# Performance work log

Measured on AMD Instinct MI355X. Metric: run time of the kernel, lower is better.

## Reference

```python
"""One inference step (1 layer) of a hybrid diffusion / flow-matching trunk with parallel head groups.

Each layer is a single sandwich-normalised, adaLN-modulated mixer sub-layer. One combined input projection
feeds two parallel head groups that read the same normalised input:
  * group A: differential attention (8 heads, two softmax maps per head, learned lambda, per-head RMS subln),
    2-D axial rotary on latent queries/keys, context keys carry no position;
  * group B: bidirectional RG-LRU (8 block-diagonal gate blocks, centred width-4 depthwise conv,
    separate gates/decays per direction, forward + backward states summed).
Each group's output is multiplied by its own SiLU gate path, then both are concatenated into one output projection.
Context tokens (modulated by c_ctx) read only context; latent tokens (modulated by c) read all context + all latents.

Inputs:
  x_prompt  (BATCH, SEQ, D_MODEL)           context tokens of new requests (group i)
  x_sample  (DEC_BATCH, DEC_SEQ, D_MODEL)   noisy latent grid tokens (group ii), row = t // GRID_W, col = t % GRID_W
  cache_k   (DEC_BATCH, DEPTH, PAST_LEN, N_ATT_HEADS, 2*DIFF_HEAD_DIM)   cached context keys [k1 | k2]
  cache_v   (DEC_BATCH, DEPTH, PAST_LEN, N_ATT_HEADS, V_HEAD_DIM)       cached context values
  state_lru (DEC_BATCH, DEPTH, 2, D_LRU)    final context RG-LRU states [forward, backward]
  c         (DEC_BATCH, D_MODEL)            conditioning vector of the latent requests
  c_ctx     (D_MODEL,)                      learned constant conditioning vector for context tokens
  + layer weights (stacked along a leading DEPTH axis)
Returns the tuple (y_prompt, y_sample, new_k, new_v, new_state_lru):
  y_prompt      (BATCH, SEQ, D_MODEL)
  y_sample      (DEC_BATCH, DEC_SEQ, D_MODEL)
  new_k         (BATCH, DEPTH, SEQ, N_ATT_HEADS, 2*DIFF_HEAD_DIM)
  new_v         (BATCH, DEPTH, SEQ, N_ATT_HEADS, V_HEAD_DIM)
  new_state_lru (BATCH, DEPTH, 2, D_LRU)
"""
import math
import jax, jax.numpy as jnp
from jax import lax

D_MODEL = 1024
BATCH = 16
SEQ = 256
DEPTH = 1
DEC_BATCH = 4
DEC_SEQ = 4096
PAST_LEN = 512

GRID_W = 64
N_ATT_HEADS = 8
DIFF_HEAD_DIM = 64
V_HEAD_DIM = 2 * DIFF_HEAD_DIM
QK_WIDTH = N_ATT_HEADS * 2 * DIFF_HEAD_DIM
D_ATT = N_ATT_HEADS * V_HEAD_DIM
D_LRU = 1024
N_LRU_BLOCKS = 8
LRU_BLOCK = D_LRU // N_LRU_BLOCKS
CONV_WIDTH = 4
LRU_C = 8.0
D_MIX = D_ATT + D_LRU
SPLITS = (QK_WIDTH, 2 * QK_WIDTH, 2 * QK_WIDTH + D_ATT, 2 * QK_WIDTH + 2 * D_ATT, 2 * QK_WIDTH + 2 * D_ATT + D_LRU)
D_IN_TOTAL = 2 * QK_WIDTH + 2 * D_ATT + 2 * D_LRU
ROPE_BASE = 10000.0
Q_BLOCK = 128
EPS = 1e-6


def rms_norm(x, g):
    xf = x.astype(jnp.float32)
    y = xf * lax.rsqrt(jnp.mean(xf * xf, axis=-1, keepdims=True) + EPS)
    return (y * g.astype(jnp.float32)).astype(x.dtype)


def modulation(cond, w_ada, b_ada):
    m = jax.nn.silu(cond) @ w_ada + b_ada
    shift, scale, gate = jnp.split(m, 3, axis=-1)
    return shift, scale, gate


def axial_rope(t):
    T = t.shape[1]
    rows = T // GRID_W
    row = jnp.repeat(jnp.arange(rows, dtype=jnp.float32), GRID_W)
    col = jnp.tile(jnp.arange(GRID_W, dtype=jnp.float32), rows)
    half = DIFF_HEAD_DIM // 2
    nf = half // 2
    inv = ROPE_BASE ** (-jnp.arange(nf, dtype=jnp.float32) * 2.0 / half)

    def rot(x, pos):
        ang = pos[:, None] * inv[None, :]
        cos = jnp.cos(ang)[None, :, None, None, :]
        sin = jnp.sin(ang)[None, :, None, None, :]
        xf = x.astype(jnp.float32)
        x1, x2 = xf[..., :nf], xf[..., nf:]
        return jnp.concatenate([x1 * cos - x2 * sin, x1 * sin + x2 * cos], axis=-1).astype(x.dtype)

    return jnp.concatenate([rot(t[..., :half], row), rot(t[..., half:], col)], axis=-1)


def diff_attention(q, k, v, lam):
    B, S, H, _, d = q.shape
    nb = S // Q_BLOCK
    scale = 1.0 / math.sqrt(d)
    qb = q.reshape(B, nb, Q_BLOCK, H, 2, d).transpose(1, 0, 2, 3, 4, 5)

    def one_block(qblk):
        s = jnp.einsum('bqhmd,bkhmd->bhmqk', qblk, k).astype(jnp.float32) * scale
        p = jax.nn.softmax(s, axis=-1)
        a = p[:, :, 0] - lam * p[:, :, 1]
        return jnp.einsum('bhqk,bkhe->bqhe', a.astype(v.dtype), v)

    o = lax.map(one_block, qb)
    return o.transpose(1, 0, 2, 3, 4).reshape(B, S, H, v.shape[-1])


def centred_conv(x, w, b):
    T = x.shape[1]
    left = (CONV_WIDTH - 1) // 2
    right = CONV_WIDTH - 1 - left
    xp = jnp.pad(x, ((0, 0), (left, right), (0, 0)))
    y = b
    for j in range(CONV_WIDTH):
        y = y + xp[:, j:j + T] * w[j]
    return y


def lru_coeffs(x, w_r, b_r, w_i, b_i, lam):
    B, T, D = x.shape
    xr = x.reshape(B, T, N_LRU_BLOCKS, LRU_BLOCK)
    r = jax.nn.sigmoid(jnp.einsum('btnc,ncd->btnd', xr, w_r).reshape(B, T, D) + b_r)
    i = jax.nn.sigmoid(jnp.einsum('btnc,ncd->btnd', xr, w_i).reshape(B, T, D) + b_i)
    log_a = -LRU_C * r.astype(jnp.float32) * jax.nn.softplus(-lam.astype(jnp.float32))
    a = jnp.exp(log_a)
    mult = jnp.sqrt(-jnp.expm1(2.0 * log_a))
    return a, mult * (i * x).astype(jnp.float32)


def linear_scan(a, b, h0, reverse):
    def comb(l, r):
        al, bl = l
        ar, br = r
        return al * ar, ar * bl + br
    A, Bc = lax.associative_scan(comb, (a, b), axis=1, reverse=reverse)
    return Bc + A * h0.astype(jnp.float32)[:, None, :]


def sublayer(x, shift, scale, gate, ctx_k, ctx_v, h0_f, h0_b, use_rope, layer,
             g_pre, w_in, lq1, lk1, lq2, lk2, g_subln, conv_w, conv_b,
             w_r, b_r, w_i, b_i, lru_lam, w_out, g_post):
    B, T, _ = x.shape
    h = rms_norm(x, g_pre) * (1.0 + scale) + shift
    p = h @ w_in
    q, k, v, g_att, x_lru, g_lru = jnp.split(p, SPLITS, axis=-1)
    q = q.reshape(B, T, N_ATT_HEADS, 2, DIFF_HEAD_DIM)
    k = k.reshape(B, T, N_ATT_HEADS, 2, DIFF_HEAD_DIM)
    v = v.reshape(B, T, N_ATT_HEADS, V_HEAD_DIM)
    if use_rope:
        q = axial_rope(q)
        k = axial_rope(k)
    if ctx_k is None:
        k_all, v_all = k, v
    else:
        k_all = jnp.concatenate([ctx_k, k], axis=1)
        v_all = jnp.concatenate([ctx_v, v], axis=1)
    lam_init = 0.8 - 0.6 * math.exp(-0.3 * layer)
    lam = (jnp.exp(jnp.sum(lq1.astype(jnp.float32) * lk1.astype(jnp.float32)))
           - jnp.exp(jnp.sum(lq2.astype(jnp.float32) * lk2.astype(jnp.float32))) + lam_init)
    o = diff_attention(q, k_all, v_all, lam)
    att = (rms_norm(o, g_subln) * (1.0 - lam_init)).reshape(B, T, D_ATT) * jax.nn.silu(g_att)
    u = centred_conv(x_lru, conv_w, conv_b)
    a_f, b_f = lru_coeffs(u, w_r[0], b_r[0], w_i[0], b_i[0], lru_lam[0])
    a_b, b_b = lru_coeffs(u, w_r[1], b_r[1], w_i[1], b_i[1], lru_lam[1])
    hf = linear_scan(a_f, b_f, h0_f, False)
    hb = linear_scan(a_b, b_b, h0_b, True)
    lru = (hf + hb).astype(x.dtype) * jax.nn.silu(g_lru)
    out = jnp.concatenate([att, lru], axis=-1) @ w_out
    x_new = x + gate * rms_norm(out, g_post)
    k_flat = k.reshape(B, T, N_ATT_HEADS, 2 * DIFF_HEAD_DIM)
    state = jnp.stack([hf[:, -1], hb[:, 0]], axis=1).astype(x.dtype)
    return x_new, k_flat, v, state


def setup_inputs(seed: int = 0) -> dict:
    key = jax.random.key(seed)
    ks = jax.random.split(key, 32)
    f32 = jnp.float32
    nrm = lambda k, s, sc: jax.random.normal(k, s, f32) * sc
    a0 = jax.random.uniform(ks[20], (DEPTH, 2, D_LRU), f32, 0.9, 0.999)
    s0 = a0 ** (1.0 / LRU_C)
    return {
        "x_prompt": nrm(ks[0], (BATCH, SEQ, D_MODEL), 1.0),
        "x_sample": nrm(ks[1], (DEC_BATCH, DEC_SEQ, D_MODEL), 1.0),
        "cache_k": nrm(ks[2], (DEC_BATCH, DEPTH, PAST_LEN, N_ATT_HEADS, 2 * DIFF_HEAD_DIM), 1.0),
        "cache_v": nrm(ks[3], (DEC_BATCH, DEPTH, PAST_LEN, N_ATT_HEADS, V_HEAD_DIM), 1.0),
        "state_lru": nrm(ks[4], (DEC_BATCH, DEPTH, 2, D_LRU), 0.5),
        "c": nrm(ks[5], (DEC_BATCH, D_MODEL), 1.0),
        "c_ctx": nrm(ks[6], (D_MODEL,), 1.0),
        "w_ada": nrm(ks[7], (DEPTH, D_MODEL, 3 * D_MODEL), 0.5 * D_MODEL ** -0.5),
        "b_ada": nrm(ks[8], (DEPTH, 3 * D_MODEL), 0.02),
        "g_pre": 1.0 + nrm(ks[9], (DEPTH, D_MODEL), 0.02),
        "w_in": nrm(ks[10], (DEPTH, D_MODEL, D_IN_TOTAL), D_MODEL ** -0.5),
        "lambda_q1": nrm(ks[11], (DEPTH, DIFF_HEAD_DIM), 0.1),
        "lambda_k1": nrm(ks[12], (DEPTH, DIFF_HEAD_DIM), 0.1),
        "lambda_q2": nrm(ks[13], (DEPTH, DIFF_HEAD_DIM), 0.1),
        "lambda_k2": nrm(ks[14], (DEPTH, DIFF_HEAD_DIM), 0.1),
        "g_subln": 1.0 + nrm(ks[15], (DEPTH, V_HEAD_DIM), 0.02),
        "conv_w": nrm(ks[16], (DEPTH, CONV_WIDTH, D_LRU), CONV_WIDTH ** -0.5),
        "conv_b": nrm(ks[17], (DEPTH, D_LRU), 0.02),
        "w_rgate": nrm(ks[18], (DEPTH, 2, N_LRU_BLOCKS, LRU_BLOCK, LRU_BLOCK), LRU_BLOCK ** -0.5),
        "b_rgate": nrm(ks[19], (DEPTH, 2, D_LRU), 0.02),
        "w_igate": nrm(ks[21], (DEPTH, 2, N_LRU_BLOCKS, LRU_BLOCK, LRU_BLOCK), LRU_BLOCK ** -0.5),
        "b_igate": nrm(ks[22], (DEPTH, 2, D_LRU), 0.02),
        "lru_lambda": jnp.log(s0) - jnp.log1p(-s0),
        "w_out": nrm(ks[23], (DEPTH, D_MIX, D_MODEL), D_MIX ** -0.5),
        "g_post": 1.0 + nrm(ks[24], (DEPTH, D_MODEL), 0.02),
    }


def reference(x_prompt, x_sample, cache_k, cache_v, state_lru, c, c_ctx, w_ada, b_ada, g_pre, w_in,
              lambda_q1, lambda_k1, lambda_q2, lambda_k2, g_subln, conv_w, conv_b,
              w_rgate, b_rgate, w_igate, b_igate, lru_lambda, w_out, g_post):
    y_p = x_prompt
    y_s = x_sample
    Bp = x_prompt.shape[0]
    Bd, Kc = cache_k.shape[0], cache_k.shape[2]
    zeros = jnp.zeros((Bp, D_LRU), jnp.float32)
    new_ks, new_vs, new_sts = [], [], []
    for l in range(DEPTH):
        w = (g_pre[l], w_in[l], lambda_q1[l], lambda_k1[l], lambda_q2[l], lambda_k2[l], g_subln[l],
             conv_w[l], conv_b[l], w_rgate[l], b_rgate[l], w_igate[l], b_igate[l], lru_lambda[l],
             w_out[l], g_post[l])
        sh, sc, gt = modulation(c_ctx, w_ada[l], b_ada[l])
        y_p, k_l, v_l, st_l = sublayer(y_p, sh, sc, gt, None, None, zeros, zeros, False, l, *w)
        new_ks.append(k_l)
        new_vs.append(v_l)
        new_sts.append(st_l)
        sh, sc, gt = modulation(c[:, None, :], w_ada[l], b_ada[l])
        ctx_k = cache_k[:, l].reshape(Bd, Kc, N_ATT_HEADS, 2, DIFF_HEAD_DIM)
        y_s, _, _, _ = sublayer(y_s, sh, sc, gt, ctx_k, cache_v[:, l], state_lru[:, l, 0], state_lru[:, l, 1],
                                True, l, *w)
    new_k = jnp.stack(new_ks, axis=1)
    new_v = jnp.stack(new_vs, axis=1)
    new_state_lru = jnp.stack(new_sts, axis=1)
    return (y_p, y_s, new_k, new_v, new_state_lru)
```

## Files before the change

### kernel.hip

```cpp
#include <hip/hip_runtime.h>
#include <cstdio>
#include <cstdint>

#ifndef MULTI_LAUNCH
#define MULTI_LAUNCH 0
#endif

#define DI __device__ __forceinline__
typedef unsigned short bf16_t;
typedef short bf16x8 __attribute__((ext_vector_type(8)));
typedef float f32x16 __attribute__((ext_vector_type(16)));
typedef float f32x4 __attribute__((ext_vector_type(4)));
typedef float f32x2 __attribute__((ext_vector_type(2)));
typedef unsigned u32x4 __attribute__((ext_vector_type(4)));
typedef unsigned u32x2 __attribute__((ext_vector_type(2)));
typedef __bf16 bf16x2_t __attribute__((ext_vector_type(2)));
#define MFMA32(a, b, c) __builtin_amdgcn_mfma_f32_32x32x16_bf16((a), (b), (c), 0, 0, 0)

constexpr int NTOK = 20480, NCTX = 4096, NTHR = 512, NWAVE = 8;
constexpr float EPSF = 1e-6f;
constexpr int OUT_NK = 20971520, OUT_NV = 25165824, OUT_ST = 29360128;

struct Params {
  const float *x_prompt, *x_sample, *cache_k, *cache_v, *state_lru, *c, *c_ctx, *w_ada, *b_ada, *g_pre, *w_in;
  const float *lq1, *lk1, *lq2, *lk2, *g_subln, *conv_w, *conv_b, *w_rgate, *b_rgate, *w_igate, *b_igate, *lru_lambda, *w_out, *g_post;
  float* out;
  float* mod;
  bf16_t* winT;
  bf16_t* woutT;
  bf16_t* wgT;
  bf16_t* h;
  bf16_t* q;
  bf16_t* Kc;
  bf16_t* Ks;
  bf16_t* Vtc;
  bf16_t* Vts;
  bf16_t* gatt;
  bf16_t* xlru;
  bf16_t* glru;
  float* agg;
  float* carry;
  float* o2;
  unsigned* bar;
  int phase_lo, phase_hi;
};

DI int lane_id() { return (int)__builtin_amdgcn_mbcnt_hi(~0u, __builtin_amdgcn_mbcnt_lo(~0u, 0u)); }
#define TID_DECL int lane_v_ = lane_id(); asm volatile("" : "+v"(lane_v_)); const int lane = lane_v_; const int wave = wv; const int tid = wave * 64 + lane; (void)tid; (void)lane; (void)wave;
DI unsigned pack2(float lo, float hi) { f32x2 v = {lo, hi}; bf16x2_t b = __builtin_convertvector(v, bf16x2_t); return __builtin_bit_cast(unsigned, b); }
DI float bflo(unsigned u) { return __uint_as_float(u << 16); }
DI float bfhi(unsigned u) { return __uint_as_float(u & 0xffff0000u); }
DI float bf1(bf16_t h) { return __uint_as_float(((unsigned)h) << 16); }
DI bf16_t f2bf(float f) { return (bf16_t)(pack2(f, 0.f) & 0xffffu); }
DI float frcp(float x) { return __builtin_amdgcn_rcpf(x); }
DI float siluf(float x) { return x * frcp(1.f + __expf(-x)); }
DI float sigm(float x) { return frcp(1.f + __expf(-x)); }
DI int crow(int reg, int hh) { return (reg & 3) + 8 * (reg >> 2) + 4 * hh; }
typedef unsigned u32x2s __attribute__((ext_vector_type(2)));
DI float xother32(float x, int hh) { const u32x2s t = __builtin_amdgcn_permlane32_swap(__float_as_uint(x), __float_as_uint(x), false, false); return __uint_as_float(hh ? t.x : t.y); }
DI const float* xrow(const Params& p, int tok) { return tok < NCTX ? p.x_prompt + (size_t)tok * 1024 : p.x_sample + (size_t)(tok - NCTX) * 1024; }
DI int modidx(int tok) { return tok < NCTX ? 0 : 1 + ((tok - NCTX) >> 12); }

__shared__ __attribute__((aligned(16))) char lds[131072];

DI void transpose_tile(const float* src, size_t sld, bf16_t* dst, size_t dld, int r0, int c0, float* sm, int wv) {
  const int lx = lane_id(), ly = wv;
#pragma unroll
  for (int i = 0; i < 8; ++i) { const int r = ly + 8 * i; sm[r * 65 + lx] = src[(size_t)(r0 + r) * sld + c0 + lx]; }
  __syncthreads();
  const int rp = lx & 31, cs = lx >> 5;
#pragma unroll
  for (int i = 0; i < 4; ++i) { const int cc = cs + 2 * ly + 16 * i;
    *(unsigned*)(dst + (size_t)(c0 + cc) * dld + r0 + 2 * rp) = pack2(sm[(2 * rp) * 65 + cc], sm[(2 * rp + 1) * 65 + cc]); }
  __syncthreads();
}

DI void mod_unit(const Params& p, int u, int wv) {
  float* sc = (float*)lds;
  float* red = sc + 5120;
  TID_DECL
  for (int i = tid; i < 5120; i += NTHR) { const int mi = i >> 10, k = i & 1023; const float cv = (mi == 0) ? p.c_ctx[k] : p.c[(mi - 1) * 1024 + k]; sc[i] = siluf(cv); }
  __syncthreads();
  const int col = tid & 31, kg = tid >> 5, n = u * 32 + col;
  float a0 = 0.f, a1 = 0.f, a2 = 0.f, a3 = 0.f, a4 = 0.f;
#pragma unroll 8
  for (int k = kg * 64; k < kg * 64 + 64; ++k) {
    const float w = p.w_ada[(size_t)k * 3072 + n];
    a0 += sc[k] * w; a1 += sc[1024 + k] * w; a2 += sc[2048 + k] * w; a3 += sc[3072 + k] * w; a4 += sc[4096 + k] * w;
  }
  red[(kg * 5 + 0) * 32 + col] = a0; red[(kg * 5 + 1) * 32 + col] = a1; red[(kg * 5 + 2) * 32 + col] = a2; red[(kg * 5 + 3) * 32 + col] = a3; red[(kg * 5 + 4) * 32 + col] = a4;
  __syncthreads();
  if (tid < 160) { const int mi = tid >> 5, cc = tid & 31; float s = p.b_ada[u * 32 + cc];
#pragma unroll
    for (int g = 0; g < 16; ++g) s += red[(g * 5 + mi) * 32 + cc];
    p.mod[mi * 3072 + u * 32 + cc] = s; }
  __syncthreads();
}

DI void phase0(const Params& p, int wv) {
  constexpr int NU_MOD = 96, NU_WIN = 1536, NU_WOUT = 512, NU_G = 128, NU_CV = 512, NU_CK = 512;
  constexpr int TOTAL = NU_MOD + NU_WIN + NU_WOUT + NU_G + NU_CV + NU_CK;
  float* sm = (float*)lds;
  for (int u = blockIdx.x; u < TOTAL; u += gridDim.x) {
    int v = u;
    if (v < NU_MOD) { mod_unit(p, v, wv); continue; } v -= NU_MOD;
    if (v < NU_WIN) { const int tr = v / 96, tc = v % 96; transpose_tile(p.w_in, 6144, p.winT, 1024, tr * 64, tc * 64, sm, wv); continue; } v -= NU_WIN;
    if (v < NU_WOUT) { const int tr = v / 16, tc = v % 16; transpose_tile(p.w_out, 1024, p.woutT, 2048, tr * 64, tc * 64, sm, wv); continue; } v -= NU_WOUT;
    if (v < NU_G) { const int mtx = v >> 2, t = v & 3; const int dir = mtx >> 4, gate = (mtx >> 3) & 1, blk = mtx & 7;
      const float* src = (gate ? p.w_igate : p.w_rgate) + (size_t)(dir * 8 + blk) * 16384;
      transpose_tile(src, 128, p.wgT + (size_t)mtx * 16384, 128, (t >> 1) * 64, (t & 1) * 64, sm, wv); continue; } v -= NU_G;
    if (v < NU_CV) { const int bh = v >> 4, t = v & 15; const int b = bh >> 3, hd = bh & 7;
      const float* src = p.cache_v + (size_t)b * 512 * 1024 + hd * 128;
      transpose_tile(src, 1024, p.Vts + (size_t)bh * 128 * 4608, 4608, (t >> 1) * 64, (t & 1) * 64, sm, wv); continue; } v -= NU_CV;
    { const size_t i0 = (size_t)v * 4096 + (wv * 64 + lane_id()) * 8; const size_t b = i0 / (512 * 1024), rem = i0 % (512 * 1024);
      const f32x4 x0 = *(const f32x4*)(p.cache_k + i0), x1 = *(const f32x4*)(p.cache_k + i0 + 4);
      u32x4 w; w.x = pack2(x0[0], x0[1]); w.y = pack2(x0[2], x0[3]); w.z = pack2(x1[0], x1[1]); w.w = pack2(x1[2], x1[3]);
      *(u32x4*)(p.Ks + b * (size_t)4608 * 1024 + rem) = w; }
  }
}

DI void phase1(const Params& p, int wv) {
  TID_DECL
  for (int u = blockIdx.x; u < NTOK / NWAVE; u += gridDim.x) {
    const int tok = u * NWAVE + wave; const float* x = xrow(p, tok); const float* md = p.mod + modidx(tok) * 3072;
    f32x4 xv[4]; float ss = 0.f;
#pragma unroll
    for (int i = 0; i < 4; ++i) { xv[i] = *(const f32x4*)(x + lane * 4 + 256 * i); ss += xv[i][0] * xv[i][0] + xv[i][1] * xv[i][1] + xv[i][2] * xv[i][2] + xv[i][3] * xv[i][3]; }
#pragma unroll
    for (int o = 32; o >= 1; o >>= 1) ss += __shfl_xor(ss, o);
    const float rstd = rsqrtf(ss * (1.f / 1024.f) + EPSF);
#pragma unroll
    for (int i = 0; i < 4; ++i) { const int col = lane * 4 + 256 * i;
      const f32x4 g = *(const f32x4*)(p.g_pre + col), sh = *(const f32x4*)(md + col), scl = *(const f32x4*)(md + 1024 + col);
      float o[4];
#pragma unroll
      for (int j = 0; j < 4; ++j) o[j] = xv[i][j] * rstd * g[j] * (1.f + scl[j]) + sh[j];
      u32x2 w; w.x = pack2(o[0], o[1]); w.y = pack2(o[2], o[3]);
      *(u32x2*)(p.h + (size_t)tok * 1024 + col) = w; }
  }
}

template <int MT> struct GemmRegs { u32x4 a[MT], b[4]; };
template <int MT>
DI void g_load(const bf16_t* A, int lda, const bf16_t* Bt, int ldb, int m0, int n0, int k0, GemmRegs<MT>& g, int tid) {
  const unsigned offa = (unsigned)(((tid >> 3) * lda + (tid & 7) * 8) * 2), offb = (unsigned)(((tid >> 3) * ldb + (tid & 7) * 8) * 2);
  const char* Ab = (const char*)(A + (size_t)m0 * lda + (k0 & 1023));
  const char* Bb = (const char*)(Bt + (size_t)n0 * ldb + k0);
#pragma unroll
  for (int i = 0; i < MT; ++i) g.a[i] = *(const u32x4*)(Ab + (size_t)i * 64 * lda * 2 + offa);
#pragma unroll
  for (int i = 0; i < 4; ++i) g.b[i] = *(const u32x4*)(Bb + (size_t)i * 64 * ldb * 2 + offb);
}
template <int MT>
DI void g_store(char* buf, const GemmRegs<MT>& g, int tid) {
#pragma unroll
  for (int i = 0; i < MT; ++i) { const int id = tid + NTHR * i, row = id >> 3, ch = id & 7; *(u32x4*)(buf + row * 128 + ((ch ^ ((row >> 1) & 7)) << 4)) = g.a[i]; }
#pragma unroll
  for (int i = 0; i < 4; ++i) { const int id = tid + NTHR * i, row = id >> 3, ch = id & 7; *(u32x4*)(buf + MT * 8192 + row * 128 + ((ch ^ ((row >> 1) & 7)) << 4)) = g.b[i]; }
}
template <int MT>
DI void g_compute(const char* buf, f32x16 (&acc)[MT][2], int wr, int wc, int lane, char* nbuf, const GemmRegs<MT>& g, int tid, bool st) {
  const int r = lane & 31, hh = lane >> 5;
#pragma unroll
  for (int ks = 0; ks < 4; ++ks) { const int chunk = 2 * ks + hh; bf16x8 af[MT], bg[2];
#pragma unroll
    for (int mt = 0; mt < MT; ++mt) { const int row = wr * (32 * MT) + mt * 32 + r; af[mt] = *(const bf16x8*)(buf + row * 128 + ((chunk ^ ((row >> 1) & 7)) << 4)); }
#pragma unroll
    for (int nt = 0; nt < 2; ++nt) { const int row = wc * 64 + nt * 32 + r; bg[nt] = *(const bf16x8*)(buf + MT * 8192 + row * 128 + ((chunk ^ ((row >> 1) & 7)) << 4)); }
#pragma unroll
    for (int mt = 0; mt < MT; ++mt)
#pragma unroll
      for (int nt = 0; nt < 2; ++nt) acc[mt][nt] = MFMA32(af[mt], bg[nt], acc[mt][nt]);
    if (st) {
      { const int id = tid + NTHR * ks, row = id >> 3, ch = id & 7; *(u32x4*)(nbuf + MT * 8192 + row * 128 + ((ch ^ ((row >> 1) & 7)) << 4)) = g.b[ks]; }
      if (ks < MT) { const int id = tid + NTHR * ks, row = id >> 3, ch = id & 7; *(u32x4*)(nbuf + row * 128 + ((ch ^ ((row >> 1) & 7)) << 4)) = g.a[ks]; }
    }
  }
}
template <int MT>
DI void gemm_tile(const bf16_t* A, const bf16_t* A2, int lda, const bf16_t* Bt, int ldb, int K, int m0, int n0, f32x16 (&acc)[MT][2], int wv) {
  TID_DECL const int wr = wave >> 2, wc = wave & 3;
  constexpr int STAGE = MT * 8192 + 32768;
  GemmRegs<MT> gA, gB; const int nk = K >> 6;
  auto ldk = [&](int kt, GemmRegs<MT>& g) { const int kc = kt < nk ? kt : nk - 1; g_load<MT>(kc < 16 ? A : A2, lda, Bt, ldb, m0, n0, kc << 6, g, tid); };
  ldk(0, gA); g_store<MT>(lds, gA, tid); ldk(1, gA); ldk(2, gB); __syncthreads();
  __builtin_amdgcn_sched_barrier(0);
#pragma unroll
  for (int mt = 0; mt < MT; ++mt)
#pragma unroll
    for (int nt = 0; nt < 2; ++nt)
#pragma unroll
      for (int i = 0; i < 16; ++i) acc[mt][nt][i] = 0.f;
  for (int kt = 0; kt < nk; kt += 2) {
    g_compute<MT>(lds, acc, wr, wc, lane, lds + STAGE, gA, tid, true);
    ldk(kt + 3, gA);
    __syncthreads();
    g_compute<MT>(lds + STAGE, acc, wr, wc, lane, lds, gB, tid, kt + 2 < nk);
    ldk(kt + 4, gB);
    __syncthreads();
  }
}

DI void phase2(const Params& p, int wv) {
  TID_DECL const int wr = wave >> 2, wc = wave & 3, r = lane & 31, hh = lane >> 5;
  constexpr int NT_N = 24, NT_M = 80;
  const bool xmap = gridDim.x == 256;
  for (int i = 0; i < (xmap ? 8 : (NT_N * NT_M + (int)gridDim.x - 1) / (int)gridDim.x); ++i) {
    const int u = blockIdx.x + i * gridDim.x;
    int tm, tn;
    if (xmap) { const int x = blockIdx.x & 7, j = blockIdx.x >> 3, s = i * 8 + x; if (s >= 60) break; tm = (s / 3) * 4 + (j >> 3); tn = (s % 3) * 8 + (j & 7); }
    else { if (u >= NT_N * NT_M) break; tm = u / NT_N; tn = u % NT_N; }
    const int m0 = tm * 256, n0 = tn * 256;
    f32x16 acc[4][2];
    gemm_tile<4>(p.h, p.h, 1024, p.winT, 1024, 1024, m0, n0, acc, wv);
    const int ctype = n0 >> 10; const bool ctx = m0 < NCTX;
    const int b = ctx ? (m0 >> 8) : ((m0 - NCTX) >> 12);
    int hh_o = hh; asm volatile("" : "+v"(hh_o));
#pragma unroll
    for (int mt = 0; mt < 4; ++mt) {
      const int rowbase = m0 + wr * 128 + mt * 32;
      const int tseq = ctx ? (rowbase & 255) : ((rowbase - NCTX) & 4095);
#pragma unroll
      for (int nt = 0; nt < 2; ++nt) {
        __builtin_amdgcn_sched_barrier(0);
        const int cin = (n0 & 1023) + wc * 64 + nt * 32 + r;
        f32x16 v = acc[mt][nt];
        if (ctype <= 1) {
          if (!ctx) {
            const int i = (lane & 15) + (hh_o & 0); const bool second = (lane & 16) != 0;
            const float inv = __builtin_amdgcn_exp2f(-(float)i * 0.8304820237218405f);
#pragma unroll
            for (int reg = 0; reg < 16; ++reg) {
              const int t = tseq + crow(reg, hh_o);
              const float pos = (nt & 1) ? (float)(t & 63) : (float)(t >> 6);
              const float ang = pos * inv; const float sn = __sinf(ang), cs = __cosf(ang);
              const float x = v[reg]; const float xp = __shfl_xor(x, 16);
              v[reg] = second ? (xp * sn + x * cs) : (x * cs - xp * sn);
            }
          }
          if (ctype == 0) {
#pragma unroll
            for (int reg = 0; reg < 16; ++reg) p.q[(size_t)(rowbase + crow(reg, hh)) * 1024 + cin] = f2bf(v[reg] * 0.18033688011112042f);
          } else {
#pragma unroll
            for (int reg = 0; reg < 16; ++reg) { const int tok = rowbase + crow(reg, hh);
              if (ctx) { p.Kc[(size_t)tok * 1024 + cin] = f2bf(v[reg]); p.out[OUT_NK + (size_t)tok * 1024 + cin] = v[reg]; }
              else { const int t = tseq + crow(reg, hh); p.Ks[((size_t)b * 4608 + 512 + t) * 1024 + cin] = f2bf(v[reg]); } }
          }
        } else if (ctype == 2) {
          const int hd = cin >> 7, e = cin & 127;
          bf16_t* vt = ctx ? p.Vtc + ((size_t)(b * 8 + hd) * 128 + e) * 256 + tseq : p.Vts + ((size_t)(b * 8 + hd) * 128 + e) * 4608 + 512 + tseq;
#pragma unroll
          for (int g = 0; g < 4; ++g) { u32x2 w; w.x = pack2(v[4 * g], v[4 * g + 1]); w.y = pack2(v[4 * g + 2], v[4 * g + 3]); *(u32x2*)(vt + 8 * g + 4 * hh) = w; }
          if (ctx) {
#pragma unroll
            for (int reg = 0; reg < 16; ++reg) p.out[OUT_NV + (size_t)(rowbase + crow(reg, hh)) * 1024 + cin] = v[reg];
          }
        } else {
          bf16_t* dst = (ctype == 3) ? p.gatt : (ctype == 4) ? p.xlru : p.glru;
#pragma unroll
          for (int reg = 0; reg < 16; ++reg) dst[(size_t)(rowbase + crow(reg, hh)) * 1024 + cin] = f2bf(v[reg]);
        }
      }
    }
  }
}

DI float softplusf(float x) { return x > 20.f ? x : log1pf(__expf(x)); }
template <bool PASS2>
DI void lru_unit(const Params& p, int unit, int wv) {
  TID_DECL const int r = lane & 31, hh = lane >> 5;
  const int c2 = unit >> 3, blk = unit & 7; const int tok0 = c2 * 128, ch0 = blk * 128;
  const bool ctx = tok0 < NCTX;
  const int seq_start = ctx ? (tok0 & ~255) : (NCTX + ((tok0 - NCTX) & ~4095)); const int seq_len = ctx ? 256 : 4096;
  const int b = ctx ? (tok0 >> 8) : ((tok0 - NCTX) >> 12);
  char* sU = lds;
  float* sS = (float*)(lds + 32768);
  { const int cc = tid & 15, tg = tid >> 4; const int c8 = ch0 + cc * 8;
    float xin[7][8];
#pragma unroll
    for (int j = 0; j < 7; ++j) { const int tok = tok0 + tg * 4 - 1 + j; const bool ok = tok >= seq_start && tok < seq_start + seq_len;
      u32x4 w = {0u, 0u, 0u, 0u}; if (ok) w = *(const u32x4*)(p.xlru + (size_t)tok * 1024 + c8);
      xin[j][0] = bflo(w.x); xin[j][1] = bfhi(w.x); xin[j][2] = bflo(w.y); xin[j][3] = bfhi(w.y); xin[j][4] = bflo(w.z); xin[j][5] = bfhi(w.z); xin[j][6] = bflo(w.w); xin[j][7] = bfhi(w.w); }
    float cw[4][8], cb[8];
#pragma unroll
    for (int j = 0; j < 4; ++j) { const f32x4 w0 = *(const f32x4*)(p.conv_w + j * 1024 + c8), w1 = *(const f32x4*)(p.conv_w + j * 1024 + c8 + 4);
      cw[j][0] = w0[0]; cw[j][1] = w0[1]; cw[j][2] = w0[2]; cw[j][3] = w0[3]; cw[j][4] = w1[0]; cw[j][5] = w1[1]; cw[j][6] = w1[2]; cw[j][7] = w1[3]; }
    { const f32x4 b0 = *(const f32x4*)(p.conv_b + c8), b1 = *(const f32x4*)(p.conv_b + c8 + 4); cb[0] = b0[0]; cb[1] = b0[1]; cb[2] = b0[2]; cb[3] = b0[3]; cb[4] = b1[0]; cb[5] = b1[1]; cb[6] = b1[2]; cb[7] = b1[3]; }
#pragma unroll
    for (int t = 0; t < 4; ++t) { float uu[8];
#pragma unroll
      for (int e = 0; e < 8; ++e) uu[e] = cb[e] + cw[0][e] * xin[t][e] + cw[1][e] * xin[t + 1][e] + cw[2][e] * xin[t + 2][e] + cw[3][e] * xin[t + 3][e];
      u32x4 w; w.x = pack2(uu[0], uu[1]); w.y = pack2(uu[2], uu[3]); w.z = pack2(uu[4], uu[5]); w.w = pack2(uu[6], uu[7]);
      const int row = tg * 4 + t; *(u32x4*)(sU + row * 256 + ((cc ^ (row & 15)) << 4)) = w; }
  }
  __syncthreads();
  const int cg = wave & 3, th = wave >> 2;
  const int chl = cg * 32 + r, ch = ch0 + chl;
  const int chunk = c2 * 2 + th;
  const int cfirst = seq_start >> 6, clast = (seq_start + seq_len - 64) >> 6;
  float hf[2][16];
#pragma unroll
  for (int dir = 0; dir < 2; ++dir) {
    __builtin_amdgcn_sched_barrier(0);
    f32x16 acc[2][2];
#pragma unroll
    for (int g = 0; g < 2; ++g)
#pragma unroll
      for (int mt = 0; mt < 2; ++mt)
#pragma unroll
        for (int i = 0; i < 16; ++i) acc[g][mt][i] = 0.f;
    const bf16_t* wr_ = p.wgT + ((size_t)((dir * 2 + 0) * 8 + blk) * 128 + chl) * 128;
    const bf16_t* wi_ = p.wgT + ((size_t)((dir * 2 + 1) * 8 + blk) * 128 + chl) * 128;
#pragma unroll
    for (int ks = 0; ks < 8; ++ks) { const int chunkk = 2 * ks + hh;
      const bf16x8 br = *(const bf16x8*)(wr_ + chunkk * 8), bi = *(const bf16x8*)(wi_ + chunkk * 8);
      bf16x8 af[2];
#pragma unroll
      for (int mt = 0; mt < 2; ++mt) { const int row = th * 64 + mt * 32 + r; af[mt] = *(const bf16x8*)(sU + row * 256 + ((chunkk ^ (row & 15)) << 4)); }
#pragma unroll
      for (int mt = 0; mt < 2; ++mt) { acc[0][mt] = MFMA32(af[mt], br, acc[0][mt]); acc[1][mt] = MFMA32(af[mt], bi, acc[1][mt]); }
    }
    __builtin_amdgcn_sched_barrier(0);
    const float brg = p.b_rgate[dir * 1024 + ch], big = p.b_igate[dir * 1024 + ch];
    const float sp8 = -8.f * softplusf(-p.lru_lambda[dir * 1024 + ch]);
#pragma unroll
    for (int mt = 0; mt < 2; ++mt)
#pragma unroll
      for (int reg = 0; reg < 16; ++reg) { const int row = th * 64 + mt * 32 + crow(reg, hh);
        const float rg = sigm(acc[0][mt][reg] + brg), ig = sigm(acc[1][mt][reg] + big);
        const float a = __expf(sp8 * rg);
        const float om = (1.f - a) * (1.f + a);
        const float uv = bf1(*(const bf16_t*)(sU + row * 256 + (((chl >> 3) ^ (row & 15)) << 4) + (chl & 7) * 2));
        acc[0][mt][reg] = a; acc[1][mt][reg] = __builtin_amdgcn_sqrtf(om) * ig * uv; }
    __builtin_amdgcn_sched_barrier(0);
    float GA[8], GB[8], OA[8], OB[8];
#pragma unroll
    for (int mt = 0; mt < 2; ++mt)
#pragma unroll
      for (int g = 0; g < 4; ++g) { const int i = mt * 4 + g;
        const float a0 = acc[0][mt][4 * g], a1 = acc[0][mt][4 * g + 1], a2 = acc[0][mt][4 * g + 2], a3 = acc[0][mt][4 * g + 3];
        const float b0 = acc[1][mt][4 * g], b1 = acc[1][mt][4 * g + 1], b2 = acc[1][mt][4 * g + 2], b3 = acc[1][mt][4 * g + 3];
        GA[i] = (a0 * a1) * (a2 * a3);
        GB[i] = (dir == 0) ? ((b0 * a1 + b1) * a2 + b2) * a3 + b3 : ((b3 * a2 + b2) * a1 + b1) * a0 + b0;
        OA[i] = xother32(GA[i], hh); OB[i] = xother32(GB[i], hh); }
    const bool mefirst = (dir == 0) ? (hh == 0) : (hh == 1);
    float hcar = 0.f;
    if (PASS2) hcar = p.carry[((size_t)dir * 320 + chunk) * 1024 + ch];
    float cin_[8]; float ap = 1.f; float cur = hcar;
#pragma unroll
    for (int ii = 0; ii < 8; ++ii) { const int i = (dir == 0) ? ii : 7 - ii;
      const float fA = mefirst ? GA[i] : OA[i], fB = mefirst ? GB[i] : OB[i], sA_ = mefirst ? OA[i] : GA[i], sB_ = mefirst ? OB[i] : GB[i];
      cin_[i] = mefirst ? cur : (fA * cur + fB);
      cur = sA_ * (fA * cur + fB) + sB_; ap *= fA * sA_; }
    if (!PASS2) { if (hh == 0) { float* ag = p.agg + ((size_t)dir * 320 + chunk) * 2048 + ch; ag[0] = ap; ag[1024] = cur; } }
    else {
#pragma unroll
      for (int mt = 0; mt < 2; ++mt)
#pragma unroll
        for (int g = 0; g < 4; ++g) { const int i = mt * 4 + g; float hv = cin_[i];
          if (dir == 0) {
#pragma unroll
            for (int j = 0; j < 4; ++j) { hv = acc[0][mt][4 * g + j] * hv + acc[1][mt][4 * g + j]; hf[mt][4 * g + j] = hv; }
          } else {
#pragma unroll
            for (int j = 3; j >= 0; --j) { hv = acc[0][mt][4 * g + j] * hv + acc[1][mt][4 * g + j]; hf[mt][4 * g + j] += hv; }
            if (ctx && chunk == cfirst && mt == 0 && g == 0 && hh == 0) p.out[OUT_ST + (size_t)b * 2048 + 1024 + ch] = hv;
          }
        }
      if (dir == 0 && ctx && chunk == clast && hh == 1) p.out[OUT_ST + (size_t)b * 2048 + ch] = hf[1][15];
    }
  }
  if (PASS2) {
#pragma unroll
    for (int mt = 0; mt < 2; ++mt)
#pragma unroll
      for (int reg = 0; reg < 16; ++reg) sS[(th * 64 + mt * 32 + crow(reg, hh)) * 128 + chl] = hf[mt][reg];
    __syncthreads();
    const int cc = tid & 15, tg = tid >> 4;
#pragma unroll
    for (int t = 0; t < 4; ++t) { const int row = tg * 4 + t; const int tok = tok0 + row;
      const f32x4 s0 = *(const f32x4*)(sS + row * 128 + cc * 8), s1 = *(const f32x4*)(sS + row * 128 + cc * 8 + 4);
      const u32x4 gw = *(const u32x4*)(p.glru + (size_t)tok * 1024 + ch0 + cc * 8);
      u32x4 w;
      w.x = pack2(s0[0] * siluf(bflo(gw.x)), s0[1] * siluf(bfhi(gw.x))); w.y = pack2(s0[2] * siluf(bflo(gw.y)), s0[3] * siluf(bfhi(gw.y)));
      w.z = pack2(s1[0] * siluf(bflo(gw.z)), s1[1] * siluf(bfhi(gw.z))); w.w = pack2(s1[2] * siluf(bflo(gw.w)), s1[3] * siluf(bfhi(gw.w)));
      *(u32x4*)(p.glru + (size_t)tok * 1024 + ch0 + cc * 8) = w; }
  }
  __syncthreads();
}

DI void phase_carry(const Params& p, int wv) {
  TID_DECL
  const int g = blockIdx.x * NTHR + tid;
  if (g >= 40960) return;
  const int ch = g & 1023, sq = (g >> 10) % 20, dir = g / 20480;
  const bool ctx = sq < 16;
  const int cfirst = ctx ? sq * 4 : 64 + (sq - 16) * 64, n = ctx ? 4 : 64;
  float h = ctx ? 0.f : p.state_lru[(size_t)(sq - 16) * 2048 + dir * 1024 + ch];
  const float* ag = p.agg + (size_t)dir * 320 * 2048 + ch; float* cy = p.carry + (size_t)dir * 320 * 1024 + ch;
  if (dir == 0) {
#pragma unroll 8
    for (int j = 0; j < n; ++j) { const int c = cfirst + j; const float a = ag[(size_t)c * 2048], b = ag[(size_t)c * 2048 + 1024]; cy[(size_t)c * 1024] = h; h = a * h + b; }
  } else {
#pragma unroll 8
    for (int j = n - 1; j >= 0; --j) { const int c = cfirst + j; const float a = ag[(size_t)c * 2048], b = ag[(size_t)c * 2048 + 1024]; cy[(size_t)c * 1024] = h; h = a * h + b; }
  }
}

DI float lambda_full(const Params& p, int lane) {
  float a = p.lq1[lane] * p.lk1[lane], c = p.lq2[lane] * p.lk2[lane];
#pragma unroll
  for (int o = 32; o >= 1; o >>= 1) { a += __shfl_xor(a, o); c += __shfl_xor(c, o); }
  return __expf(a) - __expf(c) + 0.2f;
}
DI int kperm(int r) { return (r & ~12) | ((r & 4) << 1) | ((r & 8) >> 1); }

typedef unsigned u32x2v __attribute__((ext_vector_type(2)));
DI float xmax32(float x) { const u32x2v t = __builtin_amdgcn_permlane32_swap(__float_as_uint(x), __float_as_uint(x), false, false); return fmaxf(__uint_as_float(t.x), __uint_as_float(t.y)); }
DI float max3f(float a, float b, float c) { float r_; asm("v_max3_f32 %0, %1, %2, %3" : "=v"(r_) : "v"(a), "v"(b), "v"(c)); return r_; }
DI float xsum32(float x) { const u32x2v t = __builtin_amdgcn_permlane32_swap(__float_as_uint(x), __float_as_uint(x), false, false); return __uint_as_float(t.x) + __uint_as_float(t.y); }

DI void attn_item(const Params& p, bool ctx, int b, int hd, int qb, int wv) {
  TID_DECL const int r = lane & 31, hh = lane >> 5;
  const int rg = wave >> 1, m = wave & 1;
  const int Tk = ctx ? 256 : 4608;
  const bf16_t* Kb = (ctx ? p.Kc + (size_t)b * 256 * 1024 : p.Ks + (size_t)b * 4608 * 1024) + hd * 128;
  const bf16_t* Vb = ctx ? p.Vtc + (size_t)(b * 8 + hd) * 128 * 256 : p.Vts + (size_t)(b * 8 + hd) * 128 * 4608;
  const int tokq = (ctx ? b * 256 : NCTX + b * 4096) + qb * 128 + rg * 32 + r;
  bf16x8 qf[4];
#pragma unroll
  for (int ks = 0; ks < 4; ++ks) qf[ks] = *(const bf16x8*)(p.q + (size_t)tokq * 1024 + hd * 128 + m * 64 + ks * 16 + hh * 8);
  f32x16 O[4];
#pragma unroll
  for (int et = 0; et < 4; ++et)
#pragma unroll
    for (int i = 0; i < 16; ++i) O[et][i] = 0.f;
  float mrun, lsum = 0.f;
  const int krow0 = tid >> 4, kch = tid & 15;
  const int vrow0 = tid >> 3, vch = tid & 7;
  struct Stg { u32x4 k[2], v[2]; };
  auto ld_tile = [&](int kt, Stg& g) {
#pragma unroll
    for (int i = 0; i < 2; ++i) {
      g.k[i] = *(const u32x4*)(Kb + (size_t)(kt * 64 + krow0 + 32 * i) * 1024 + kch * 8);
      g.v[i] = *(const u32x4*)(Vb + (size_t)(vrow0 + 64 * i) * Tk + kt * 64 + vch * 8); }
  };
  auto st_tile = [&](char* buf, const Stg& g) {
#pragma unroll
    for (int i = 0; i < 2; ++i) { const int kr_ = krow0 + 32 * i; *(u32x4*)(buf + kr_ * 256 + ((kch ^ (kr_ & 15)) << 4)) = g.k[i];
      const int vr = vrow0 + 64 * i; *(u32x4*)(buf + 16384 + vr * 128 + ((vch ^ ((vr >> 1) & 7)) << 4)) = g.v[i]; }
  };
  const int kr = kperm(r);
#define SB_MEM ((void)0)
  auto compute_S = [&](const char* buf, f32x16 (&s)[2]) {
    bf16x8 kf[2][4];
#pragma unroll
    for (int sub = 0; sub < 2; ++sub) { const int krow = sub * 32 + kr;
#pragma unroll
      for (int ks = 0; ks < 4; ++ks) { const int chunk = m * 8 + 2 * ks + hh; kf[sub][ks] = *(const bf16x8*)(buf + krow * 256 + ((chunk ^ (krow & 15)) << 4)); } }
    SB_MEM;
#pragma unroll
    for (int sub = 0; sub < 2; ++sub)
#pragma unroll
      for (int i = 0; i < 16; ++i) s[sub][i] = 0.f;
#pragma unroll
    for (int ks = 0; ks < 4; ++ks)
#pragma unroll
      for (int sub = 0; sub < 2; ++sub) s[sub] = MFMA32(kf[sub][ks], qf[ks], s[sub]);
    SB_MEM;
  };
  auto rowmax = [&](const f32x16 (&s)[2]) {
    float mx = max3f(s[0][0], s[0][1], s[0][2]);
#pragma unroll
    for (int i = 3; i < 15; i += 2) mx = max3f(mx, s[0][i], s[0][i + 1]);
    mx = max3f(mx, s[0][15], s[1][0]);
#pragma unroll
    for (int i = 1; i < 15; i += 2) mx = max3f(mx, s[1][i], s[1][i + 1]);
    mx = fmaxf(mx, s[1][15]);
    return xmax32(mx);
  };
  auto softmax_pv = [&](const char* buf, const f32x16 (&s)[2]) {
    bf16x8 pf[4]; float ps = 0.f;
#pragma unroll
    for (int sub = 0; sub < 2; ++sub) { float pv[16];
#pragma unroll
      for (int i = 0; i < 16; ++i) { pv[i] = __builtin_amdgcn_exp2f(s[sub][i] - mrun); ps += pv[i]; }
#pragma unroll
      for (int s2 = 0; s2 < 2; ++s2) { u32x4 w; w.x = pack2(pv[8 * s2], pv[8 * s2 + 1]); w.y = pack2(pv[8 * s2 + 2], pv[8 * s2 + 3]); w.z = pack2(pv[8 * s2 + 4], pv[8 * s2 + 5]); w.w = pack2(pv[8 * s2 + 6], pv[8 * s2 + 7]);
        pf[sub * 2 + s2] = __builtin_bit_cast(bf16x8, w); }
    }
    lsum += ps;
    bf16x8 vf[2][4];
#pragma unroll
    for (int et = 0; et < 4; ++et) { const int vr = et * 32 + r; vf[0][et] = *(const bf16x8*)(buf + 16384 + vr * 128 + (((hh) ^ ((vr >> 1) & 7)) << 4)); }
    SB_MEM;
#pragma unroll
    for (int s4 = 0; s4 < 4; ++s4) {
      if (s4 < 3) {
#pragma unroll
        for (int et = 0; et < 4; ++et) { const int vr = et * 32 + r; const int chunk = 2 * (s4 + 1) + hh; vf[(s4 + 1) & 1][et] = *(const bf16x8*)(buf + 16384 + vr * 128 + ((chunk ^ ((vr >> 1) & 7)) << 4)); }
      }
      SB_MEM;
#pragma unroll
      for (int et = 0; et < 4; ++et) O[et] = MFMA32(vf[s4 & 1][et], pf[s4], O[et]);
      SB_MEM;
    }
  };
  const int nkt = Tk >> 6;
  Stg gA, gB;
  ld_tile(0, gA); ld_tile(1, gB); st_tile(lds, gA); st_tile(lds + 32768, gB);
  ld_tile(2, gA); ld_tile(3, gB);
  __syncthreads();
  f32x16 sc[2];
  compute_S(lds, sc);
  mrun = rowmax(sc);
  int o0 = 0, o1 = 32768, o2 = 65536;
  auto step = [&](int kt, Stg& g) {
    st_tile(lds + o2, g);
    { const int kt4 = (kt + 4 < nkt) ? kt + 4 : nkt - 1; ld_tile(kt4, g); }
    f32x16 sn[2];
    compute_S(lds + o1, sn);
    softmax_pv(lds + o0, sc);
    const float mx = rowmax(sn);
    if (__any(mx > mrun + 8.f)) {
      asm volatile("" ::: "memory");
      const float mn = fmaxf(mrun, mx); const float alpha = __builtin_amdgcn_exp2f(mrun - mn); mrun = mn; lsum *= alpha;
#pragma unroll
      for (int et = 0; et < 4; ++et)
#pragma unroll
        for (int i = 0; i < 16; ++i) O[et][i] *= alpha;
    }
#pragma unroll
    for (int sub = 0; sub < 2; ++sub) sc[sub] = sn[sub];
    __syncthreads();
    const int t = o0; o0 = o1; o1 = o2; o2 = t;
  };
  int kt = 0;
  for (; kt + 1 < nkt - 1; kt += 2) { step(kt, gA); step(kt + 1, gB); }
  if (kt < nkt - 1) step(kt, gA);
  softmax_pv(lds + o0, sc);
  __syncthreads();
  const float lam = lambda_full(p, lane);
  const float ltot = xsum32(lsum);
  float* ex = (float*)lds + rg * 4096;
  if (m == 1) { const float i2 = lam / ltot;
#pragma unroll
    for (int et = 0; et < 4; ++et)
#pragma unroll
      for (int i = 0; i < 16; ++i) ex[(et * 32 + crow(i, hh)) * 32 + r] = O[et][i] * i2; }
  __syncthreads();
  if (m == 0) {
    const float i1 = 1.f / ltot; float ss = 0.f;
#pragma unroll
    for (int et = 0; et < 4; ++et)
#pragma unroll
      for (int i = 0; i < 16; ++i) { const float o = O[et][i] * i1 - ex[(et * 32 + crow(i, hh)) * 32 + r]; O[et][i] = o; ss += o * o; }
    ss = xsum32(ss);
    const float rstd = rsqrtf(ss * (1.f / 128.f) + EPSF) * 0.8f;
#pragma unroll
    for (int et = 0; et < 4; ++et)
#pragma unroll
      for (int g = 0; g < 4; ++g) { const int e0 = et * 32 + 8 * g + 4 * hh;
        const f32x4 gs = *(const f32x4*)(p.g_subln + e0);
        const u32x2 ga = *(const u32x2*)(p.gatt + (size_t)tokq * 1024 + hd * 128 + e0);
        const float v0 = O[et][4 * g] * rstd * gs[0] * siluf(bflo(ga.x)), v1 = O[et][4 * g + 1] * rstd * gs[1] * siluf(bfhi(ga.x));
        const float v2 = O[et][4 * g + 2] * rstd * gs[2] * siluf(bflo(ga.y)), v3 = O[et][4 * g + 3] * rstd * gs[3] * siluf(bfhi(ga.y));
        u32x2 w; w.x = pack2(v0, v1); w.y = pack2(v2, v3);
        *(u32x2*)(p.gatt + (size_t)tokq * 1024 + hd * 128 + e0) = w; }
  }
  __syncthreads();
}

DI void phase4(const Params& p, int wv) {
  const int G = gridDim.x;
  const bool xmap = (G & 7) == 0 && (1024 % G) == 0 && (256 % G) == 0;
  for (int it = blockIdx.x; it < 1024; it += G) {
    int b, hd, qb;
    if (xmap) { const int j = blockIdx.x >> 3, i = it / G; const int idx = i * (G >> 3) + j; hd = blockIdx.x & 7; b = idx >> 5; qb = idx & 31; }
    else { b = it >> 8; hd = (it >> 5) & 7; qb = it & 31; }
    attn_item(p, false, b, hd, qb, wv);
  }
  for (int it = blockIdx.x; it < 256; it += G) {
    int b, hd, qb;
    if (xmap) { const int j = blockIdx.x >> 3, i = it / G; const int idx = i * (G >> 3) + j; hd = blockIdx.x & 7; b = idx >> 1; qb = idx & 1; }
    else { b = it >> 4; hd = (it >> 1) & 7; qb = it & 1; }
    attn_item(p, true, b, hd, qb, wv);
  }
  for (int u = blockIdx.x; u < 1280; u += G) lru_unit<true>(p, u, wv);
}

DI void phase5(const Params& p, int wv) {
  TID_DECL const int wr = wave >> 2, wc = wave & 3, r = lane & 31, hh = lane >> 5;
  const bool xmap = gridDim.x == 256;
  for (int i = 0; i < (xmap ? 3 : (640 + (int)gridDim.x - 1) / (int)gridDim.x); ++i) {
    const int u = blockIdx.x + i * gridDim.x;
    int tm, tn;
    if (xmap) { const int x = blockIdx.x & 7, j = blockIdx.x >> 3, s = i * 8 + x; if (s >= 20) break; tm = s * 8 + (j >> 2); tn = j & 3; }
    else { if (u >= 640) break; tm = u >> 2; tn = u & 3; }
    const int m0 = tm * 128, n0 = tn * 256;
    f32x16 acc[2][2];
    gemm_tile<2>(p.gatt, p.glru, 1024, p.woutT, 2048, 2048, m0, n0, acc, wv);
#pragma unroll
    for (int mt = 0; mt < 2; ++mt)
#pragma unroll
      for (int nt = 0; nt < 2; ++nt)
#pragma unroll
        for (int reg = 0; reg < 16; ++reg) p.o2[(size_t)(m0 + wr * 64 + mt * 32 + crow(reg, hh)) * 1024 + n0 + wc * 64 + nt * 32 + r] = acc[mt][nt][reg];
  }
}

DI void phase6(const Params& p, int wv) {
  TID_DECL
  for (int u = blockIdx.x; u < NTOK / NWAVE; u += gridDim.x) {
    const int tok = u * NWAVE + wave; const float* x = xrow(p, tok); const float* md = p.mod + modidx(tok) * 3072 + 2048; const float* o = p.o2 + (size_t)tok * 1024;
    f32x4 ov[4]; float ss = 0.f;
#pragma unroll
    for (int i = 0; i < 4; ++i) { ov[i] = *(const f32x4*)(o + lane * 4 + 256 * i); ss += ov[i][0] * ov[i][0] + ov[i][1] * ov[i][1] + ov[i][2] * ov[i][2] + ov[i][3] * ov[i][3]; }
#pragma unroll
    for (int s = 32; s >= 1; s >>= 1) ss += __shfl_xor(ss, s);
    const float rstd = rsqrtf(ss * (1.f / 1024.f) + EPSF);
#pragma unroll
    for (int i = 0; i < 4; ++i) { const int col = lane * 4 + 256 * i;
      const f32x4 g = *(const f32x4*)(p.g_post + col), gt = *(const f32x4*)(md + col), xv = *(const f32x4*)(x + col);
      f32x4 y;
#pragma unroll
      for (int j = 0; j < 4; ++j) y[j] = xv[j] + gt[j] * (ov[i][j] * rstd * g[j]);
      *(f32x4*)(p.out + (size_t)tok * 1024 + col) = y; }
  }
}

#define XB_TMO      128
#define XB_XCNT(j)  (256  + 64 * (j))
#define XB_XSUB(j)  (1280 + 64 * (j))
#define XB_XGEN(j)  (2304 + 64 * (j))
#define XB_TOP      3328
#define XB_TOPGEN   3392
#define XCD_BAR_WORDS 3456
#define XB_SPIN_CAP (1u << 20)
__shared__ uint4 xb_words;
DI unsigned xb_ld(unsigned* p) { return __hip_atomic_load(p, __ATOMIC_RELAXED, __HIP_MEMORY_SCOPE_AGENT); }
DI unsigned xb_add(unsigned* p, unsigned v) { return __hip_atomic_fetch_add(p, v, __ATOMIC_RELAXED, __HIP_MEMORY_SCOPE_AGENT); }
DI unsigned xb_xcc_id() { return (unsigned)__builtin_amdgcn_s_getreg((3 << 11) | 20) & 0xFu; }
#define XB_SPIN(cond, bar) do { unsigned _sp = 0; while (cond) { __builtin_amdgcn_s_sleep(1); \
    if ((++_sp & 255u) == 0u) { if (xb_ld(&(bar)[XB_TMO])) break; if (_sp > XB_SPIN_CAP) { atomicAdd(&(bar)[XB_TMO], 1u); break; } } } } while (0)
DI void xcd_barrier_complete(unsigned* bar, unsigned x, unsigned& nloc, unsigned& nx) {
  const unsigned G = gridDim.x;
  unsigned sum, cnt, mine, sp = 0u;
  for (;;) {
    sum = 0u; cnt = 0u; mine = 0u;
#pragma unroll
    for (unsigned j = 0; j < 16; ++j) { const unsigned c = xb_ld(&bar[XB_XCNT(j)]); sum += c; cnt += (c > 0u) ? 1u : 0u; mine = (j == x) ? c : mine; }
    if (sum == G) break;
    __builtin_amdgcn_s_sleep(1);
    if ((++sp & 255u) == 0u) { if (xb_ld(&bar[XB_TMO])) break; if (sp > XB_SPIN_CAP) { atomicAdd(&bar[XB_TMO], 1u); break; } }
  }
  nloc = mine > 0u ? mine : 1u; nx = cnt > 0u ? cnt : 1u;
}
DI void grid_barrier(unsigned* bar, bool leader) {
  asm volatile("s_waitcnt vmcnt(0)" ::: "memory");
  __syncthreads();
  if (leader) {
    volatile unsigned* st = (volatile unsigned*)&xb_words;
    const unsigned x = xb_xcc_id();
    __builtin_amdgcn_s_waitcnt(0);
    unsigned nloc = st[0], nx = st[1];
    if (nloc == 0u) { xcd_barrier_complete(bar, x, nloc, nx); st[0] = nloc; st[1] = nx; }
    const unsigned old = xb_add(&bar[XB_XSUB(x)], 1u);
    const unsigned gen = old / nloc;
    if (old + 1u == (gen + 1u) * nloc) {
      __builtin_amdgcn_fence(__ATOMIC_RELEASE, "agent");
      asm volatile("s_waitcnt vmcnt(0)" ::: "memory");
      const unsigned og = xb_add(&bar[XB_TOP], 1u);
      const unsigned tg = og / nx;
      if (og + 1u == (tg + 1u) * nx) xb_add(&bar[XB_TOPGEN], 1u);
      else XB_SPIN(xb_ld(&bar[XB_TOPGEN]) == tg, bar);
      __builtin_amdgcn_fence(__ATOMIC_ACQUIRE, "agent");
      xb_add(&bar[XB_XGEN(x)], 1u);
      asm volatile("s_waitcnt vmcnt(0)" ::: "memory");
    } else {
      XB_SPIN(xb_ld(&bar[XB_XGEN(x)]) == gen, bar);
      __builtin_amdgcn_fence(__ATOMIC_ACQUIRE, "agent");
      asm volatile("s_waitcnt vmcnt(0)" ::: "memory");
    }
  }
  __syncthreads();
}

__global__ void __launch_bounds__(512) fwd_megakernel(Params p) {
  const int lo = p.phase_lo, hi = p.phase_hi;
  const int wv = __builtin_amdgcn_readfirstlane((int)(threadIdx.x >> 6));
  const bool leader = (wv == 0) && (lane_id() == 0);
  if (hi - lo > 1) {
    if (leader) { xb_words = make_uint4(0u, 0u, 0u, 0u); (void)xb_add(&p.bar[XB_XCNT(xb_xcc_id())], 1u); }
    __syncthreads();
  }
  if (lo <= 0 && hi > 0) phase0(p, wv);
  if (lo < 1 && hi > 1) grid_barrier(p.bar, leader);
  if (lo <= 1 && hi > 1) phase1(p, wv);
  if (lo < 2 && hi > 2) grid_barrier(p.bar, leader);
  if (lo <= 2 && hi > 2) phase2(p, wv);
  if (lo < 3 && hi > 3) grid_barrier(p.bar, leader);
  if (lo <= 3 && hi > 3) { for (int u = blockIdx.x; u < 1280; u += gridDim.x) lru_unit<false>(p, u, wv); }
  if (lo < 4 && hi > 4) grid_barrier(p.bar, leader);
  if (lo <= 4 && hi > 4) { phase_carry(p, wv); grid_barrier(p.bar, leader); phase4(p, wv); }
  if (lo < 5 && hi > 5) grid_barrier(p.bar, leader);
  if (lo <= 5 && hi > 5) phase5(p, wv);
  if (lo < 6 && hi > 6) grid_barrier(p.bar, leader);
  if (lo <= 6 && hi > 6) phase6(p, wv);
}

extern "C" void kernel_launch(void* const* d_in, const int* in_sizes, int n_in, void* d_out, int out_size, void* d_ws, size_t ws_size, hipStream_t stream) {
  static int grid_blocks = 0;
  if (!grid_blocks) {
    int dev = 0, cus = 0, per_cu = 0;
    (void)hipGetDevice(&dev);
    (void)hipDeviceGetAttribute(&cus, hipDeviceAttributeMultiprocessorCount, dev);
    (void)hipOccupancyMaxActiveBlocksPerMultiprocessor(&per_cu, fwd_megakernel, NTHR, 0);
    if (per_cu > 1) per_cu = 1;
    if (per_cu < 1) per_cu = 1;
    grid_blocks = cus * per_cu;
  }
  Params p{};
  const float** fp = (const float**)&p;
  for (int i = 0; i < 25; ++i) fp[i] = (const float*)d_in[i];
  p.out = (float*)d_out;
  char* w = (char*)d_ws; size_t off = 0;
  auto take = [&](size_t bytes) { char* r = w + off; off += (bytes + 255) & ~(size_t)255; return r; };
  p.mod = (float*)take(5 * 3072 * 4);
  p.winT = (bf16_t*)take((size_t)6144 * 1024 * 2);
  p.woutT = (bf16_t*)take((size_t)1024 * 2048 * 2);
  p.wgT = (bf16_t*)take((size_t)32 * 16384 * 2);
  p.h = (bf16_t*)d_out;
  p.q = p.h + (size_t)NTOK * 1024;
  p.Kc = (bf16_t*)take((size_t)4096 * 1024 * 2);
  p.Ks = (bf16_t*)take((size_t)4 * 4608 * 1024 * 2);
  p.Vtc = (bf16_t*)take((size_t)16 * 8 * 128 * 256 * 2);
  p.Vts = (bf16_t*)take((size_t)4 * 8 * 128 * 4608 * 2);
  p.gatt = (bf16_t*)take((size_t)NTOK * 1024 * 2);
  p.xlru = (bf16_t*)take((size_t)NTOK * 1024 * 2);
  p.glru = (bf16_t*)take((size_t)NTOK * 1024 * 2);
  p.agg = (float*)take((size_t)2 * 320 * 2048 * 4);
  p.carry = (float*)take((size_t)2 * 320 * 1024 * 4);
  p.o2 = (float*)d_out;
  p.bar = (unsigned*)take(XCD_BAR_WORDS * 4);
  if (off > ws_size) { fprintf(stderr, "workspace too small: need %zu have %zu\n", off, ws_size); return; }
#if MULTI_LAUNCH
  for (int ph = 0; ph < 7; ++ph) { p.phase_lo = ph; p.phase_hi = ph + 1; hipLaunchKernelGGL(fwd_megakernel, dim3(grid_blocks), dim3(NTHR), 0, stream, p); }
#else
  (void)hipMemsetAsync(p.bar, 0, XCD_BAR_WORDS * 4, stream);
  p.phase_lo = 0; p.phase_hi = 7;
  void* args[] = {&p};
  hipError_t e = hipLaunchCooperativeKernel((void*)fwd_megakernel, dim3(grid_blocks), dim3(NTHR), args, 0, stream);
  if (e != hipSuccess) fprintf(stderr, "cooperative launch failed: %s (grid %d)\n", hipGetErrorString(e), grid_blocks);
#endif
}
```

Measured before the change: 1.360 ms.

## Rework GEMM pipelines with direct-to-LDS loads and bf16 split output projection

Replaces register-staged GEMM tile loads with global_load_lds direct-to-LDS transfers and double-buffered LDS fragment reads. It also adds a new 256x256 GEMM engine for the output projection that writes attention and LRU halves separately as bf16, with the final norm summing them. Around this it widens the weight transposes into 64x256 strips, re-splits the modulation GEMV, tweaks the LRU gate math to exp2/fma form, and reorders the attention pipeline with wave priorities. The aim is to cut memory traffic and load latency in the heavy phases, at the cost of bf16 rounding of the projection output and more complex scheduling.

```diff
diff --git a/kernel.hip b/kernel.hip
--- a/kernel.hip
+++ b/kernel.hip
@@ -41,6 +41,7 @@
   float* agg;
   float* carry;
   float* o2;
+  float* o2b;
   unsigned* bar;
   int phase_lo, phase_hi;
 };
@@ -61,7 +62,7 @@
 DI const float* xrow(const Params& p, int tok) { return tok < NCTX ? p.x_prompt + (size_t)tok * 1024 : p.x_sample + (size_t)(tok - NCTX) * 1024; }
 DI int modidx(int tok) { return tok < NCTX ? 0 : 1 + ((tok - NCTX) >> 12); }
 
-__shared__ __attribute__((aligned(16))) char lds[131072];
+__shared__ __attribute__((aligned(16))) char lds[131072 + 16];
 
 DI void transpose_tile(const float* src, size_t sld, bf16_t* dst, size_t dld, int r0, int c0, float* sm, int wv) {
   const int lx = lane_id(), ly = wv;
@@ -72,6 +73,21 @@
 #pragma unroll
   for (int i = 0; i < 4; ++i) { const int cc = cs + 2 * ly + 16 * i;
     *(unsigned*)(dst + (size_t)(c0 + cc) * dld + r0 + 2 * rp) = pack2(sm[(2 * rp) * 65 + cc], sm[(2 * rp + 1) * 65 + cc]); }
+  __syncthreads();
+}
+
+DI void transpose_strip(const float* src, size_t sld, bf16_t* dst, size_t dld, int r0, int c0, float* sm, int wv) {
+  const int lx = lane_id(), ly = wv;
+  f32x4 v[8];
+#pragma unroll
+  for (int i = 0; i < 8; ++i) v[i] = *(const f32x4*)(src + (size_t)(r0 + ly + 8 * i) * sld + c0 + 4 * lx);
+#pragma unroll
+  for (int i = 0; i < 8; ++i) { float* row = sm + (ly + 8 * i) * 257 + 4 * lx; row[0] = v[i][0]; row[1] = v[i][1]; row[2] = v[i][2]; row[3] = v[i][3]; }
+  __syncthreads();
+  const int tid = ly * 64 + lx, rp = tid & 31, cb = tid >> 5;
+#pragma unroll
+  for (int i = 0; i < 16; ++i) { const int cc = cb + 16 * i;
+    *(unsigned*)(dst + (size_t)(c0 + cc) * dld + r0 + 2 * rp) = pack2(sm[(2 * rp) * 257 + cc], sm[(2 * rp + 1) * 257 + cc]); }
   __syncthreads();
 }
 
@@ -81,37 +97,37 @@
   TID_DECL
   for (int i = tid; i < 5120; i += NTHR) { const int mi = i >> 10, k = i & 1023; const float cv = (mi == 0) ? p.c_ctx[k] : p.c[(mi - 1) * 1024 + k]; sc[i] = siluf(cv); }
   __syncthreads();
-  const int col = tid & 31, kg = tid >> 5, n = u * 32 + col;
+  const int col = tid & 15, kg = tid >> 4, n = u * 16 + col;
   float a0 = 0.f, a1 = 0.f, a2 = 0.f, a3 = 0.f, a4 = 0.f;
-#pragma unroll 8
-  for (int k = kg * 64; k < kg * 64 + 64; ++k) {
+#pragma unroll 16
+  for (int k = kg * 32; k < kg * 32 + 32; ++k) {
     const float w = p.w_ada[(size_t)k * 3072 + n];
     a0 += sc[k] * w; a1 += sc[1024 + k] * w; a2 += sc[2048 + k] * w; a3 += sc[3072 + k] * w; a4 += sc[4096 + k] * w;
   }
-  red[(kg * 5 + 0) * 32 + col] = a0; red[(kg * 5 + 1) * 32 + col] = a1; red[(kg * 5 + 2) * 32 + col] = a2; red[(kg * 5 + 3) * 32 + col] = a3; red[(kg * 5 + 4) * 32 + col] = a4;
-  __syncthreads();
-  if (tid < 160) { const int mi = tid >> 5, cc = tid & 31; float s = p.b_ada[u * 32 + cc];
-#pragma unroll
-    for (int g = 0; g < 16; ++g) s += red[(g * 5 + mi) * 32 + cc];
-    p.mod[mi * 3072 + u * 32 + cc] = s; }
+  red[(kg * 5 + 0) * 16 + col] = a0; red[(kg * 5 + 1) * 16 + col] = a1; red[(kg * 5 + 2) * 16 + col] = a2; red[(kg * 5 + 3) * 16 + col] = a3; red[(kg * 5 + 4) * 16 + col] = a4;
+  __syncthreads();
+  if (tid < 80) { const int mi = tid >> 4, cc = tid & 15; float s = p.b_ada[u * 16 + cc];
+#pragma unroll
+    for (int g = 0; g < 32; ++g) s += red[(g * 5 + mi) * 16 + cc];
+    p.mod[mi * 3072 + u * 16 + cc] = s; }
   __syncthreads();
 }
 
 DI void phase0(const Params& p, int wv) {
-  constexpr int NU_MOD = 96, NU_WIN = 1536, NU_WOUT = 512, NU_G = 128, NU_CV = 512, NU_CK = 512;
+  constexpr int NU_MOD = 192, NU_WIN = 384, NU_WOUT = 128, NU_G = 128, NU_CV = 128, NU_CK = 512;
   constexpr int TOTAL = NU_MOD + NU_WIN + NU_WOUT + NU_G + NU_CV + NU_CK;
   float* sm = (float*)lds;
   for (int u = blockIdx.x; u < TOTAL; u += gridDim.x) {
     int v = u;
     if (v < NU_MOD) { mod_unit(p, v, wv); continue; } v -= NU_MOD;
-    if (v < NU_WIN) { const int tr = v / 96, tc = v % 96; transpose_tile(p.w_in, 6144, p.winT, 1024, tr * 64, tc * 64, sm, wv); continue; } v -= NU_WIN;
-    if (v < NU_WOUT) { const int tr = v / 16, tc = v % 16; transpose_tile(p.w_out, 1024, p.woutT, 2048, tr * 64, tc * 64, sm, wv); continue; } v -= NU_WOUT;
+    if (v < NU_WIN) { const int tr = v / 24, tc = v % 24; transpose_strip(p.w_in, 6144, p.winT, 1024, tr * 64, tc * 256, sm, wv); continue; } v -= NU_WIN;
+    if (v < NU_WOUT) { const int half = v >> 6, t = v & 63; const int tr = t >> 2, tc = t & 3;
+      transpose_strip(p.w_out + (size_t)half * 1024 * 1024, 1024, p.woutT + (size_t)half * 1024 * 1024, 1024, tr * 64, tc * 256, sm, wv); continue; } v -= NU_WOUT;
     if (v < NU_G) { const int mtx = v >> 2, t = v & 3; const int dir = mtx >> 4, gate = (mtx >> 3) & 1, blk = mtx & 7;
       const float* src = (gate ? p.w_igate : p.w_rgate) + (size_t)(dir * 8 + blk) * 16384;
       transpose_tile(src, 128, p.wgT + (size_t)mtx * 16384, 128, (t >> 1) * 64, (t & 1) * 64, sm, wv); continue; } v -= NU_G;
-    if (v < NU_CV) { const int bh = v >> 4, t = v & 15; const int b = bh >> 3, hd = bh & 7;
-      const float* src = p.cache_v + (size_t)b * 512 * 1024 + hd * 128;
-      transpose_tile(src, 1024, p.Vts + (size_t)bh * 128 * 4608, 4608, (t >> 1) * 64, (t & 1) * 64, sm, wv); continue; } v -= NU_CV;
+    if (v < NU_CV) { const int b = v >> 5, t = v & 31; const int tr = t >> 2, tc = t & 3;
+      transpose_strip(p.cache_v + (size_t)b * 512 * 1024, 1024, p.Vts + (size_t)b * 1024 * 4608, 4608, tr * 64, tc * 256, sm, wv); continue; } v -= NU_CV;
     { const size_t i0 = (size_t)v * 4096 + (wv * 64 + lane_id()) * 8; const size_t b = i0 / (512 * 1024), rem = i0 % (512 * 1024);
       const f32x4 x0 = *(const f32x4*)(p.cache_k + i0), x1 = *(const f32x4*)(p.cache_k + i0 + 4);
       u32x4 w; w.x = pack2(x0[0], x0[1]); w.y = pack2(x0[2], x0[3]); w.z = pack2(x1[0], x1[1]); w.w = pack2(x1[2], x1[3]);
@@ -121,6 +137,7 @@
 
 DI void phase1(const Params& p, int wv) {
   TID_DECL
+#pragma unroll 2
   for (int u = blockIdx.x; u < NTOK / NWAVE; u += gridDim.x) {
     const int tok = u * NWAVE + wave; const float* x = xrow(p, tok); const float* md = p.mod + modidx(tok) * 3072;
     f32x4 xv[4]; float ss = 0.f;
@@ -140,130 +157,276 @@
   }
 }
 
-template <int MT> struct GemmRegs { u32x4 a[MT], b[4]; };
+#define LDS_AS(p) ((__attribute__((address_space(3))) unsigned*)(p))
 template <int MT>
-DI void g_load(const bf16_t* A, int lda, const bf16_t* Bt, int ldb, int m0, int n0, int k0, GemmRegs<MT>& g, int tid) {
-  const unsigned offa = (unsigned)(((tid >> 3) * lda + (tid & 7) * 8) * 2), offb = (unsigned)(((tid >> 3) * ldb + (tid & 7) * 8) * 2);
+DI void g_issue(const bf16_t* A, int lda, const bf16_t* Bt, int ldb, int m0, int n0, int k0, char* stage, int tid) {
+  const int row0 = tid >> 3, ch = (tid & 7) ^ ((tid >> 4) & 7);
+  const unsigned offa = (unsigned)((row0 * lda + ch * 8) * 2), offb = (unsigned)((row0 * ldb + ch * 8) * 2);
   const char* Ab = (const char*)(A + (size_t)m0 * lda + (k0 & 1023));
   const char* Bb = (const char*)(Bt + (size_t)n0 * ldb + k0);
 #pragma unroll
-  for (int i = 0; i < MT; ++i) g.a[i] = *(const u32x4*)(Ab + (size_t)i * 64 * lda * 2 + offa);
-#pragma unroll
-  for (int i = 0; i < 4; ++i) g.b[i] = *(const u32x4*)(Bb + (size_t)i * 64 * ldb * 2 + offb);
+  for (int i = 0; i < MT; ++i) __builtin_amdgcn_global_load_lds((const unsigned*)(Ab + (size_t)i * 64 * lda * 2 + offa), LDS_AS(stage + tid * 16 + i * 8192), 16, 0, 0);
+#pragma unroll
+  for (int i = 0; i < 4; ++i) __builtin_amdgcn_global_load_lds((const unsigned*)(Bb + (size_t)i * 64 * ldb * 2 + offb), LDS_AS(stage + MT * 8192 + tid * 16 + i * 8192), 16, 0, 0);
 }
 template <int MT>
-DI void g_store(char* buf, const GemmRegs<MT>& g, int tid) {
-#pragma unroll
-  for (int i = 0; i < MT; ++i) { const int id = tid + NTHR * i, row = id >> 3, ch = id & 7; *(u32x4*)(buf + row * 128 + ((ch ^ ((row >> 1) & 7)) << 4)) = g.a[i]; }
-#pragma unroll
-  for (int i = 0; i < 4; ++i) { const int id = tid + NTHR * i, row = id >> 3, ch = id & 7; *(u32x4*)(buf + MT * 8192 + row * 128 + ((ch ^ ((row >> 1) & 7)) << 4)) = g.b[i]; }
-}
-template <int MT>
-DI void g_compute(const char* buf, f32x16 (&acc)[MT][2], int wr, int wc, int lane, char* nbuf, const GemmRegs<MT>& g, int tid, bool st) {
+DI void g_compute(const char* buf, f32x16 (&acc)[MT][2], int wr, int wc, int lane) {
   const int r = lane & 31, hh = lane >> 5;
-#pragma unroll
-  for (int ks = 0; ks < 4; ++ks) { const int chunk = 2 * ks + hh; bf16x8 af[MT], bg[2];
-#pragma unroll
-    for (int mt = 0; mt < MT; ++mt) { const int row = wr * (32 * MT) + mt * 32 + r; af[mt] = *(const bf16x8*)(buf + row * 128 + ((chunk ^ ((row >> 1) & 7)) << 4)); }
-#pragma unroll
-    for (int nt = 0; nt < 2; ++nt) { const int row = wc * 64 + nt * 32 + r; bg[nt] = *(const bf16x8*)(buf + MT * 8192 + row * 128 + ((chunk ^ ((row >> 1) & 7)) << 4)); }
+  bf16x8 af[2][MT], bg[2][2];
+  auto rd = [&](int ks, int s) { const int chunk = 2 * ks + hh;
+#pragma unroll
+    for (int nt = 0; nt < 2; ++nt) { const int row = wc * 64 + nt * 32 + r; bg[s][nt] = *(const bf16x8*)(buf + MT * 8192 + row * 128 + ((chunk ^ ((row >> 1) & 7)) << 4)); }
+#pragma unroll
+    for (int mt = 0; mt < MT; ++mt) { const int row = wr * (32 * MT) + mt * 32 + r; af[s][mt] = *(const bf16x8*)(buf + row * 128 + ((chunk ^ ((row >> 1) & 7)) << 4)); } };
+  rd(0, 0);
+  __builtin_amdgcn_sched_barrier(0);
+#pragma unroll
+  for (int ks = 0; ks < 4; ++ks) {
+    if (ks < 3) rd(ks + 1, (ks + 1) & 1);
+    __builtin_amdgcn_sched_barrier(0);
 #pragma unroll
     for (int mt = 0; mt < MT; ++mt)
 #pragma unroll
-      for (int nt = 0; nt < 2; ++nt) acc[mt][nt] = MFMA32(af[mt], bg[nt], acc[mt][nt]);
-    if (st) {
-      { const int id = tid + NTHR * ks, row = id >> 3, ch = id & 7; *(u32x4*)(nbuf + MT * 8192 + row * 128 + ((ch ^ ((row >> 1) & 7)) << 4)) = g.b[ks]; }
-      if (ks < MT) { const int id = tid + NTHR * ks, row = id >> 3, ch = id & 7; *(u32x4*)(nbuf + row * 128 + ((ch ^ ((row >> 1) & 7)) << 4)) = g.a[ks]; }
-    }
+      for (int nt = 0; nt < 2; ++nt) acc[mt][nt] = MFMA32(af[ks & 1][mt], bg[ks & 1][nt], acc[mt][nt]);
+    __builtin_amdgcn_sched_barrier(0);
   }
 }
 template <int MT>
 DI void gemm_tile(const bf16_t* A, const bf16_t* A2, int lda, const bf16_t* Bt, int ldb, int K, int m0, int n0, f32x16 (&acc)[MT][2], int wv) {
   TID_DECL const int wr = wave >> 2, wc = wave & 3;
   constexpr int STAGE = MT * 8192 + 32768;
-  GemmRegs<MT> gA, gB; const int nk = K >> 6;
-  auto ldk = [&](int kt, GemmRegs<MT>& g) { const int kc = kt < nk ? kt : nk - 1; g_load<MT>(kc < 16 ? A : A2, lda, Bt, ldb, m0, n0, kc << 6, g, tid); };
-  ldk(0, gA); g_store<MT>(lds, gA, tid); ldk(1, gA); ldk(2, gB); __syncthreads();
-  __builtin_amdgcn_sched_barrier(0);
+  const int nk = K >> 6;
+  g_issue<MT>(A, lda, Bt, ldb, m0, n0, 0, lds, tid);
 #pragma unroll
   for (int mt = 0; mt < MT; ++mt)
 #pragma unroll
     for (int nt = 0; nt < 2; ++nt)
 #pragma unroll
       for (int i = 0; i < 16; ++i) acc[mt][nt][i] = 0.f;
+  __syncthreads();
   for (int kt = 0; kt < nk; kt += 2) {
-    g_compute<MT>(lds, acc, wr, wc, lane, lds + STAGE, gA, tid, true);
-    ldk(kt + 3, gA);
+    g_issue<MT>((kt + 1) < 16 ? A : A2, lda, Bt, ldb, m0, n0, (kt + 1) << 6, lds + STAGE, tid);
+    g_compute<MT>(lds, acc, wr, wc, lane);
     __syncthreads();
-    g_compute<MT>(lds + STAGE, acc, wr, wc, lane, lds, gB, tid, kt + 2 < nk);
-    ldk(kt + 4, gB);
+    if (kt + 2 < nk) g_issue<MT>((kt + 2) < 16 ? A : A2, lda, Bt, ldb, m0, n0, (kt + 2) << 6, lds, tid);
+    g_compute<MT>(lds + STAGE, acc, wr, wc, lane);
     __syncthreads();
   }
 }
 
+namespace pg8 {
+#define PG8_LAS __attribute__((address_space(3)))
+constexpr int BM = 256, BK = 64, HALF = 128, HTB = HALF * BK * 2  , STAGE_BYTES = 8 * HTB, NXCD = 8, WGM = 8;
+
+__host__ __device__ __forceinline__ int lds_byte(int r, int c) { const int st = (r >> 4) * 2 + (c >> 5), rr = r & 15, cc = c & 31, ob = rr * 64 + cc * 2; return st * 1024 + (ob ^ (((ob >> 9) & 1) << 5)); }
+__host__ __device__ __forceinline__ void stage_rc(int b, int& R, int& C) { const int st = b / 1024, sb = b % 1024, swz = sb ^ (((sb >> 9) & 1) << 5); R = (st >> 1) * 16 + swz / 64; C = (st & 1) * 32 + (swz % 64) / 2; }
+__host__ __device__ __forceinline__ int perm32(int rho) { const int n = rho >> 4, i = rho & 15; return 8 * (i >> 2) + 4 * n + (i & 3); }
+struct Unit { int pm, pn, type; const char* a; const char* b; };
+template <class Epi, class Sched, bool ALIGN_EPI = false, bool SP2 = false>
+__device__ __forceinline__ void gemm_phase(PG8_LAS unsigned char* lds, const int K, const Sched& S, const Epi& E, const int tid_in, const int wid_in) {
+    const int tid = tid_in, wid = wid_in, lane = tid & 63, wr = wid >> 2, wc = wid & 3, fr = lane & 15, fq = lane >> 4;
+    const int nt = K / BK;
+    unsigned voffA[2], voffB[2];
+#pragma unroll
+    for (int i = 0; i < 2; ++i) { int R, C; stage_rc(tid * 16 + i * 8192, R, C); const int Rb = Epi::PERM ? ((R & ~31) + perm32(R & 31)) : R;
+        voffA[i] = (unsigned)(R * K + C) * 2u; voffB[i] = (unsigned)(Rb * K + C) * 2u; }
+    const size_t kstep = (size_t)(BK * 2);
+    const size_t hstep = (size_t)HALF * K * 2;
+    const size_t tstep = 2 * hstep; (void)tstep;
+    const unsigned ldsw = (unsigned)wid * 1024u;
+    const int aoff = lds_byte(wr * 64 + fr, fq * 8), boff = lds_byte(wc * 32 + fr, fq * 8);
+#define PG8_SA(b, h) (((b) * 2 + (h)) * HTB)
+#define PG8_SB(b, h) ((4 + (b) * 2 + (h)) * HTB)
+#define PG8_STAGE(bufoff, gbase, voff) do { _Pragma("unroll") for (int _i = 0; _i < 2; ++_i) \
+        __builtin_amdgcn_global_load_lds((const unsigned*)((const char*)(gbase) + (voff)[_i]), (PG8_LAS unsigned*)(lds + (bufoff) + ldsw + _i * 8192), 16, 0, 0); } while (0)
+#define PG8_LDA(dst, b, h) do { _Pragma("unroll") for (int m = 0; m < 4; ++m) _Pragma("unroll") for (int k = 0; k < 2; ++k) dst[m][k] = *(const PG8_LAS bf16x8*)(lds + PG8_SA(b, h) + aoff + m * 2048 + k * 1024); } while (0)
+#define PG8_LDB(dst, b, h) do { _Pragma("unroll") for (int n = 0; n < 2; ++n) _Pragma("unroll") for (int k = 0; k < 2; ++k) dst[n][k] = *(const PG8_LAS bf16x8*)(lds + PG8_SB(b, h) + boff + n * 2048 + k * 1024); } while (0)
+#define PG8_MMA(ai, bj, At, Bt) do { __builtin_amdgcn_s_setprio(1); _Pragma("unroll") for (int m = 0; m < 4; ++m) _Pragma("unroll") for (int n = 0; n < 2; ++n) _Pragma("unroll") for (int k = 0; k < 2; ++k) \
+        acc[ai][bj][m][n] = __builtin_amdgcn_mfma_f32_16x16x32_bf16(Bt[n][k], At[m][k], acc[ai][bj][m][n], 0, 0, 0); __builtin_amdgcn_s_setprio(0); } while (0)
+#define PG8_WAIT_V(n) asm volatile("s_waitcnt vmcnt(" #n ")" ::: "memory")
+#define PG8_WAIT_L(n) asm volatile("s_waitcnt lgkmcnt(" #n ")" ::: "memory")
+#define PG8_BAR __builtin_amdgcn_s_barrier()
+#define PG8_SCHED __builtin_amdgcn_sched_barrier(0)
+    Unit cur, nxt; int ui = 0;
+    if (!S.next(0, cur)) return;
+    f32x4 acc[2][2][4][2];
+#pragma unroll
+    for (int a = 0; a < 2; ++a)
+#pragma unroll
+        for (int b = 0; b < 2; ++b)
+#pragma unroll
+            for (int m = 0; m < 4; ++m)
+#pragma unroll
+                for (int n = 0; n < 2; ++n) acc[a][b][m][n] = (f32x4){0.f, 0.f, 0.f, 0.f};
+    bf16x8 At[4][2], B0[2][2], B1[2][2];
+    const char* cA = cur.a; const char* cB = cur.b;
+    S.a_ready(cur);
+    if constexpr (SP2) {
+        PG8_STAGE(PG8_SB(0, 0), cB, voffB); PG8_STAGE(PG8_SB(0, 1), cB + hstep, voffB); PG8_STAGE(PG8_SA(0, 0), cA, voffA); PG8_STAGE(PG8_SA(0, 1), cA + hstep, voffA);
+        if (wr == 1) PG8_BAR;
+        PG8_WAIT_V(2); PG8_BAR;
+        PG8_STAGE(PG8_SB(1, 0), cB + kstep, voffB); PG8_STAGE(PG8_SA(1, 0), cA + kstep, voffA); PG8_STAGE(PG8_SB(1, 1), cB + hstep + kstep, voffB);
+        PG8_WAIT_V(6); PG8_BAR;
+    } else {
+        PG8_STAGE(PG8_SB(0, 0), cB, voffB); PG8_STAGE(PG8_SA(0, 0), cA, voffA); PG8_STAGE(PG8_SB(0, 1), cB + hstep, voffB); PG8_STAGE(PG8_SA(0, 1), cA + hstep, voffA);
+        if (wr == 1) PG8_BAR;
+        PG8_WAIT_V(4); PG8_BAR;
+        PG8_STAGE(PG8_SB(1, 0), cB + kstep, voffB); PG8_STAGE(PG8_SA(1, 0), cA + kstep, voffA); PG8_STAGE(PG8_SB(1, 1), cB + hstep + kstep, voffB);
+        PG8_WAIT_V(6); PG8_BAR;
+    }
+    for (;;) {
+        const bool has_next = S.next(ui + 1, nxt);
+        const char* nA = has_next ? nxt.a : cA; const char* nB = has_next ? nxt.b : cB;
+        for (int t = 0; t < nt; t += 2) {
+            const bool last = (t == nt - 2);
+            const char* a1 = cA + (size_t)(t + 1) * kstep;
+            const char* a2 = last ? nA : cA + (size_t)(t + 2) * kstep; const char* b2 = last ? nB : cB + (size_t)(t + 2) * kstep;
+            const char* a3 = a2 + kstep; const char* b3 = b2 + kstep;
+            if (last && has_next) S.a_ready(nxt);
+            if constexpr (SP2) {
+            PG8_LDB(B0, 0, 0); PG8_LDB(B1, 0, 1); PG8_SCHED; PG8_LDA(At, 0, 0); PG8_STAGE(PG8_SA(1, 1), a1 + hstep, voffA);
+            PG8_WAIT_V(8); PG8_WAIT_L(0); PG8_BAR; PG8_MMA(0, 0, At, B0); PG8_MMA(0, 1, At, B1); PG8_BAR; PG8_SCHED;
+            PG8_LDA(At, 0, 1); PG8_STAGE(PG8_SB(0, 0), b2, voffB); PG8_STAGE(PG8_SB(0, 1), b2 + hstep, voffB); PG8_STAGE(PG8_SA(0, 0), a2, voffA);
+            PG8_WAIT_V(8); PG8_WAIT_L(0); PG8_BAR; PG8_MMA(1, 0, At, B0); PG8_MMA(1, 1, At, B1); PG8_BAR; PG8_SCHED;
+            PG8_LDB(B0, 1, 0); PG8_LDB(B1, 1, 1); PG8_SCHED; PG8_LDA(At, 1, 0); PG8_STAGE(PG8_SA(0, 1), a2 + hstep, voffA);
+            PG8_WAIT_V(8); PG8_WAIT_L(0); PG8_BAR; PG8_MMA(0, 0, At, B0); PG8_MMA(0, 1, At, B1); PG8_BAR; PG8_SCHED;
+            PG8_LDA(At, 1, 1); PG8_STAGE(PG8_SB(1, 0), b3, voffB); PG8_STAGE(PG8_SB(1, 1), b3 + hstep, voffB); PG8_STAGE(PG8_SA(1, 0), a3, voffA);
+            PG8_WAIT_V(8); PG8_WAIT_L(0); PG8_BAR; PG8_MMA(1, 0, At, B0); PG8_MMA(1, 1, At, B1); PG8_BAR; PG8_SCHED;
+            } else {
+            PG8_LDB(B0, 0, 0); PG8_SCHED; PG8_LDA(At, 0, 0); PG8_STAGE(PG8_SA(1, 1), a1 + hstep, voffA);
+            PG8_WAIT_L(8); PG8_BAR; PG8_WAIT_L(0); PG8_MMA(0, 0, At, B0); PG8_BAR; PG8_SCHED;
+            PG8_LDB(B1, 0, 1); PG8_STAGE(PG8_SB(0, 0), b2, voffB);
+            PG8_BAR; PG8_WAIT_L(0); PG8_MMA(0, 1, At, B1); PG8_BAR;
+            PG8_LDA(At, 0, 1); PG8_STAGE(PG8_SA(0, 0), a2, voffA);
+            PG8_BAR; PG8_WAIT_L(0); PG8_MMA(1, 0, At, B0); PG8_BAR; PG8_SCHED;
+            PG8_STAGE(PG8_SB(0, 1), b2 + hstep, voffB);
+            PG8_WAIT_V(6); PG8_BAR; PG8_MMA(1, 1, At, B1); PG8_BAR;
+            PG8_LDB(B0, 1, 0); PG8_SCHED; PG8_LDA(At, 1, 0); PG8_STAGE(PG8_SA(0, 1), a2 + hstep, voffA);
+            PG8_WAIT_L(8); PG8_BAR; PG8_WAIT_L(0); PG8_MMA(0, 0, At, B0); PG8_BAR; PG8_SCHED;
+            PG8_LDB(B1, 1, 1); PG8_STAGE(PG8_SB(1, 0), b3, voffB);
+            PG8_BAR; PG8_WAIT_L(0); PG8_MMA(0, 1, At, B1); PG8_BAR;
+            PG8_LDA(At, 1, 1); PG8_STAGE(PG8_SA(1, 0), a3, voffA);
+            PG8_BAR; PG8_WAIT_L(0); PG8_MMA(1, 0, At, B0); PG8_BAR; PG8_SCHED;
+            PG8_STAGE(PG8_SB(1, 1), b3 + hstep, voffB);
+            PG8_WAIT_V(6); PG8_BAR; PG8_MMA(1, 1, At, B1); PG8_BAR;
+            }
+        }
+        if constexpr (ALIGN_EPI) { if (wr == 0) PG8_BAR; }
+        if constexpr (!Epi::AFTER_DRAIN) { E(acc, cur, wr, wc, fr, fq); S.done(cur); }
+        if (!has_next) break;
+#pragma unroll
+        for (int a = 0; a < 2; ++a)
+#pragma unroll
+            for (int b = 0; b < 2; ++b)
+#pragma unroll
+                for (int m = 0; m < 4; ++m)
+#pragma unroll
+                    for (int n = 0; n < 2; ++n) acc[a][b][m][n] = (f32x4){0.f, 0.f, 0.f, 0.f};
+        cur = nxt; cA = nA; cB = nB; ++ui;
+        if constexpr (ALIGN_EPI) { if (wr == 1) PG8_BAR; }
+    }
+    PG8_WAIT_V(0);
+    if constexpr (!ALIGN_EPI) { if (wr == 0) PG8_BAR; }
+    PG8_BAR;
+    if constexpr (Epi::AFTER_DRAIN) { E.fused(acc, cur, wr, wc, fr, fq, lds, wid, lane); S.done(cur); }
+#undef PG8_SA
+#undef PG8_SB
+#undef PG8_STAGE
+#undef PG8_LDA
+#undef PG8_LDB
+#undef PG8_MMA
+#undef PG8_WAIT_V
+#undef PG8_WAIT_L
+#undef PG8_BAR
+#undef PG8_SCHED
+}
+}
+
+struct SchedIn {
+  const bf16_t* h; const bf16_t* winT; int G, c;
+  DI bool next(int i, pg8::Unit& u) const {
+    const int L = i * G + c; if (L >= 1920) return false;
+    if (L < 1600) {
+      const int wg = (G == 256) ? (L & 7) * 200 + (L >> 3) : L; const int tm = (wg / 160) * 8 + (wg % 160) % 8, tn = (wg % 160) / 8; u.pm = tm; u.pn = tn < 8 ? tn : tn + 4; u.type = 0; u.a = (const char*)(h + (size_t)tm * 256 * 1024); u.b = (const char*)(winT + (size_t)u.pn * 256 * 1024); }
+    else { const int v0 = L - 1600; const int v = (G == 256) ? (L & 7) * 40 + (v0 >> 3) : v0;
+      u.pm = v & 3; u.pn = v >> 2; u.type = 1; u.a = (const char*)(winT + (size_t)(2048 + u.pm * 256) * 1024); u.b = (const char*)(h + (size_t)u.pn * 256 * 1024); }
+    return true; }
+  DI void a_ready(const pg8::Unit&) const {}
+  DI void done(const pg8::Unit&) const {}
+};
+DI u32x4 pack8(const f32x4& a, const f32x4& b) { u32x4 w; w.x = pack2(a[0], a[1]); w.y = pack2(a[2], a[3]); w.z = pack2(b[0], b[1]); w.w = pack2(b[2], b[3]); return w; }
+struct EpiIn {
+  static constexpr bool PERM = true, AFTER_DRAIN = false;
+  struct { bf16_t *q, *Kc, *Ks, *Vtc, *Vts, *gatt, *xlru, *glru; float* out; } p;
+  DI void operator()(const f32x4 (&acc)[2][2][4][2], const pg8::Unit& u, int wr, int wc, int fr, int fq) const {
+    if (u.type == 0) {
+      const int m0 = u.pm * 256, n0 = u.pn * 256;
+      const int ctype = n0 >> 10; const bool ctx = m0 < NCTX; const bool rope = (ctype <= 1) && !ctx;
+      const int b = ctx ? (m0 >> 8) : ((m0 - NCTX) >> 12);
+      const int hh = fq >> 1;
+      float inv[2][4];
+#pragma unroll
+      for (int n = 0; n < 2; ++n)
+#pragma unroll
+        for (int j = 0; j < 4; ++j) inv[n][j] = __builtin_amdgcn_exp2f(-(float)(8 * (fq & 1) + 4 * n + j) * 0.8304820237218405f);
+#pragma unroll
+      for (int ai = 0; ai < 2; ++ai)
+#pragma unroll
+        for (int m = 0; m < 4; ++m) {
+          __builtin_amdgcn_sched_barrier(0);
+          const int tok = m0 + 128 * ai + 64 * wr + 16 * m + fr;
+          const int t = ctx ? (tok & 255) : ((tok - NCTX) & 4095);
+          float sn[2][4], cs[2][4];
+          if (rope) { const float pos = (wc & 1) ? (float)(t & 63) : (float)(t >> 6);
+#pragma unroll
+            for (int n = 0; n < 2; ++n)
+#pragma unroll
+              for (int j = 0; j < 4; ++j) { const float ang = pos * inv[n][j]; sn[n][j] = __sinf(ang); cs[n][j] = __cosf(ang); } }
+#pragma unroll
+          for (int bj = 0; bj < 2; ++bj) {
+            f32x4 v[2] = {acc[ai][bj][m][0], acc[ai][bj][m][1]};
+            const int col = (n0 & 1023) + 128 * bj + 32 * wc + 8 * fq;
+            if (rope) {
+#pragma unroll
+              for (int n = 0; n < 2; ++n)
+#pragma unroll
+                for (int j = 0; j < 4; ++j) { const float x = v[n][j]; const float xp = xother32(x, hh); v[n][j] = hh ? (xp * sn[n][j] + x * cs[n][j]) : (x * cs[n][j] - xp * sn[n][j]); }
+            }
+            if (ctype == 0) { v[0] = v[0] * 0.18033688011112042f; v[1] = v[1] * 0.18033688011112042f; *(u32x4*)(p.q + (size_t)tok * 1024 + col) = pack8(v[0], v[1]); }
+            else if (ctype == 1) {
+              if (ctx) { *(u32x4*)(p.Kc + (size_t)tok * 1024 + col) = pack8(v[0], v[1]); *(f32x4*)(p.out + OUT_NK + (size_t)tok * 1024 + col) = v[0]; *(f32x4*)(p.out + OUT_NK + (size_t)tok * 1024 + col + 4) = v[1]; }
+              else *(u32x4*)(p.Ks + ((size_t)b * 4608 + 512 + t) * 1024 + col) = pack8(v[0], v[1]);
+            } else if (ctype == 3) *(u32x4*)(p.gatt + (size_t)tok * 1024 + col) = pack8(v[0], v[1]);
+            else if (ctype == 4) *(u32x4*)(p.xlru + (size_t)tok * 1024 + col) = pack8(v[0], v[1]);
+            else if (ctype == 5) *(u32x4*)(p.glru + (size_t)tok * 1024 + col) = pack8(v[0], v[1]);
+          }
+        }
+    } else {
+      const int e0 = u.pm * 256, tk0 = u.pn * 256; const bool ctx = tk0 < NCTX;
+      const int b = ctx ? (tk0 >> 8) : ((tk0 - NCTX) >> 12);
+#pragma unroll
+      for (int ai = 0; ai < 2; ++ai)
+#pragma unroll
+        for (int m = 0; m < 4; ++m) { const int erow = e0 + 128 * ai + 64 * wr + 16 * m + fr; const int hd = erow >> 7, ee = erow & 127;
+#pragma unroll
+          for (int bj = 0; bj < 2; ++bj) { const int tok = tk0 + 128 * bj + 32 * wc + 8 * fq; const int t = ctx ? (tok & 255) : ((tok - NCTX) & 4095);
+            bf16_t* vt = ctx ? p.Vtc + ((size_t)(b * 8 + hd) * 128 + ee) * 256 + t : p.Vts + ((size_t)(b * 8 + hd) * 128 + ee) * 4608 + 512 + t;
+            *(u32x4*)vt = pack8(acc[ai][bj][m][0], acc[ai][bj][m][1]);
+            if (ctx) {
+#pragma unroll
+              for (int n = 0; n < 2; ++n)
+#pragma unroll
+                for (int j = 0; j < 4; ++j) p.out[OUT_NV + (size_t)(tok + 4 * n + j) * 1024 + erow] = acc[ai][bj][m][n][j];
+            }
+          } }
+    }
+  }
+};
 DI void phase2(const Params& p, int wv) {
-  TID_DECL const int wr = wave >> 2, wc = wave & 3, r = lane & 31, hh = lane >> 5;
-  constexpr int NT_N = 24, NT_M = 80;
-  const bool xmap = gridDim.x == 256;
-  for (int i = 0; i < (xmap ? 8 : (NT_N * NT_M + (int)gridDim.x - 1) / (int)gridDim.x); ++i) {
-    const int u = blockIdx.x + i * gridDim.x;
-    int tm, tn;
-    if (xmap) { const int x = blockIdx.x & 7, j = blockIdx.x >> 3, s = i * 8 + x; if (s >= 60) break; tm = (s / 3) * 4 + (j >> 3); tn = (s % 3) * 8 + (j & 7); }
-    else { if (u >= NT_N * NT_M) break; tm = u / NT_N; tn = u % NT_N; }
-    const int m0 = tm * 256, n0 = tn * 256;
-    f32x16 acc[4][2];
-    gemm_tile<4>(p.h, p.h, 1024, p.winT, 1024, 1024, m0, n0, acc, wv);
-    const int ctype = n0 >> 10; const bool ctx = m0 < NCTX;
-    const int b = ctx ? (m0 >> 8) : ((m0 - NCTX) >> 12);
-    int hh_o = hh; asm volatile("" : "+v"(hh_o));
-#pragma unroll
-    for (int mt = 0; mt < 4; ++mt) {
-      const int rowbase = m0 + wr * 128 + mt * 32;
-      const int tseq = ctx ? (rowbase & 255) : ((rowbase - NCTX) & 4095);
-#pragma unroll
-      for (int nt = 0; nt < 2; ++nt) {
-        __builtin_amdgcn_sched_barrier(0);
-        const int cin = (n0 & 1023) + wc * 64 + nt * 32 + r;
-        f32x16 v = acc[mt][nt];
-        if (ctype <= 1) {
-          if (!ctx) {
-            const int i = (lane & 15) + (hh_o & 0); const bool second = (lane & 16) != 0;
-            const float inv = __builtin_amdgcn_exp2f(-(float)i * 0.8304820237218405f);
-#pragma unroll
-            for (int reg = 0; reg < 16; ++reg) {
-              const int t = tseq + crow(reg, hh_o);
-              const float pos = (nt & 1) ? (float)(t & 63) : (float)(t >> 6);
-              const float ang = pos * inv; const float sn = __sinf(ang), cs = __cosf(ang);
-              const float x = v[reg]; const float xp = __shfl_xor(x, 16);
-              v[reg] = second ? (xp * sn + x * cs) : (x * cs - xp * sn);
-            }
-          }
-          if (ctype == 0) {
-#pragma unroll
-            for (int reg = 0; reg < 16; ++reg) p.q[(size_t)(rowbase + crow(reg, hh)) * 1024 + cin] = f2bf(v[reg] * 0.18033688011112042f);
-          } else {
-#pragma unroll
-            for (int reg = 0; reg < 16; ++reg) { const int tok = rowbase + crow(reg, hh);
-              if (ctx) { p.Kc[(size_t)tok * 1024 + cin] = f2bf(v[reg]); p.out[OUT_NK + (size_t)tok * 1024 + cin] = v[reg]; }
-              else { const int t = tseq + crow(reg, hh); p.Ks[((size_t)b * 4608 + 512 + t) * 1024 + cin] = f2bf(v[reg]); } }
-          }
-        } else if (ctype == 2) {
-          const int hd = cin >> 7, e = cin & 127;
-          bf16_t* vt = ctx ? p.Vtc + ((size_t)(b * 8 + hd) * 128 + e) * 256 + tseq : p.Vts + ((size_t)(b * 8 + hd) * 128 + e) * 4608 + 512 + tseq;
-#pragma unroll
-          for (int g = 0; g < 4; ++g) { u32x2 w; w.x = pack2(v[4 * g], v[4 * g + 1]); w.y = pack2(v[4 * g + 2], v[4 * g + 3]); *(u32x2*)(vt + 8 * g + 4 * hh) = w; }
-          if (ctx) {
-#pragma unroll
-            for (int reg = 0; reg < 16; ++reg) p.out[OUT_NV + (size_t)(rowbase + crow(reg, hh)) * 1024 + cin] = v[reg];
-          }
-        } else {
-          bf16_t* dst = (ctype == 3) ? p.gatt : (ctype == 4) ? p.xlru : p.glru;
-#pragma unroll
-          for (int reg = 0; reg < 16; ++reg) dst[(size_t)(rowbase + crow(reg, hh)) * 1024 + cin] = f2bf(v[reg]);
-        }
-      }
-    }
-  }
+  TID_DECL
+  SchedIn S{p.h, p.winT, (int)gridDim.x, (int)blockIdx.x};
+  EpiIn E{{p.q, p.Kc, p.Ks, p.Vtc, p.Vts, p.gatt, p.xlru, p.glru, p.out}};
+  pg8::gemm_phase<EpiIn, SchedIn, true, true>((PG8_LAS unsigned char*)lds, 1024, S, E, tid, wave);
 }
 
 DI float softplusf(float x) { return x > 20.f ? x : log1pf(__expf(x)); }
@@ -276,6 +439,15 @@
   const int b = ctx ? (tok0 >> 8) : ((tok0 - NCTX) >> 12);
   char* sU = lds;
   float* sS = (float*)(lds + 32768);
+  const int cg_ = wave & 3; const int chl_ = cg_ * 32 + r;
+  bf16x8 bw[2][8];
+  auto ldw = [&](int dir) {
+#pragma unroll
+    for (int g = 0; g < 2; ++g) { const bf16_t* wp = p.wgT + ((size_t)((dir * 2 + g) * 8 + blk) * 128 + chl_) * 128;
+#pragma unroll
+      for (int ks = 0; ks < 8; ++ks) bw[g][ks] = *(const bf16x8*)(wp + (2 * ks + hh) * 8); }
+  };
+  ldw(0);
   { const int cc = tid & 15, tg = tid >> 4; const int c8 = ch0 + cc * 8;
     float xin[7][8];
 #pragma unroll
@@ -299,10 +471,29 @@
   const int chl = cg * 32 + r, ch = ch0 + chl;
   const int chunk = c2 * 2 + th;
   const int cfirst = seq_start >> 6, clast = (seq_start + seq_len - 64) >> 6;
+  f32x16 uacc[2];
+  {
+#pragma unroll
+    for (int mt = 0; mt < 2; ++mt)
+#pragma unroll
+      for (int i = 0; i < 16; ++i) uacc[mt][i] = 0.f;
+#pragma unroll
+    for (int s = 0; s < 2; ++s) {
+      const int j0 = r - 16 * s - 8 * hh;
+      u32x4 iw;
+      iw.x = (j0 == 0 ? 0x3F80u : 0u) | (j0 == 1 ? 0x3F800000u : 0u); iw.y = (j0 == 2 ? 0x3F80u : 0u) | (j0 == 3 ? 0x3F800000u : 0u);
+      iw.z = (j0 == 4 ? 0x3F80u : 0u) | (j0 == 5 ? 0x3F800000u : 0u); iw.w = (j0 == 6 ? 0x3F80u : 0u) | (j0 == 7 ? 0x3F800000u : 0u);
+      const bf16x8 ifr = __builtin_bit_cast(bf16x8, iw);
+      const int chunkk = 2 * (2 * cg + s) + hh;
+#pragma unroll
+      for (int mt = 0; mt < 2; ++mt) { const int row = th * 64 + mt * 32 + r; const bf16x8 af = *(const bf16x8*)(sU + row * 256 + ((chunkk ^ (row & 15)) << 4)); uacc[mt] = MFMA32(af, ifr, uacc[mt]); }
+    }
+  }
   float hf[2][16];
 #pragma unroll
   for (int dir = 0; dir < 2; ++dir) {
     __builtin_amdgcn_sched_barrier(0);
+    if (dir == 1) ldw(1);
     f32x16 acc[2][2];
 #pragma unroll
     for (int g = 0; g < 2; ++g)
@@ -310,29 +501,26 @@
       for (int mt = 0; mt < 2; ++mt)
 #pragma unroll
         for (int i = 0; i < 16; ++i) acc[g][mt][i] = 0.f;
-    const bf16_t* wr_ = p.wgT + ((size_t)((dir * 2 + 0) * 8 + blk) * 128 + chl) * 128;
-    const bf16_t* wi_ = p.wgT + ((size_t)((dir * 2 + 1) * 8 + blk) * 128 + chl) * 128;
 #pragma unroll
     for (int ks = 0; ks < 8; ++ks) { const int chunkk = 2 * ks + hh;
-      const bf16x8 br = *(const bf16x8*)(wr_ + chunkk * 8), bi = *(const bf16x8*)(wi_ + chunkk * 8);
       bf16x8 af[2];
 #pragma unroll
       for (int mt = 0; mt < 2; ++mt) { const int row = th * 64 + mt * 32 + r; af[mt] = *(const bf16x8*)(sU + row * 256 + ((chunkk ^ (row & 15)) << 4)); }
 #pragma unroll
-      for (int mt = 0; mt < 2; ++mt) { acc[0][mt] = MFMA32(af[mt], br, acc[0][mt]); acc[1][mt] = MFMA32(af[mt], bi, acc[1][mt]); }
+      for (int mt = 0; mt < 2; ++mt) { acc[0][mt] = MFMA32(af[mt], bw[0][ks], acc[0][mt]); acc[1][mt] = MFMA32(af[mt], bw[1][ks], acc[1][mt]); }
     }
     __builtin_amdgcn_sched_barrier(0);
-    const float brg = p.b_rgate[dir * 1024 + ch], big = p.b_igate[dir * 1024 + ch];
-    const float sp8 = -8.f * softplusf(-p.lru_lambda[dir * 1024 + ch]);
+    const float nbr = -1.4426950408889634f * p.b_rgate[dir * 1024 + ch], nbi = -1.4426950408889634f * p.b_igate[dir * 1024 + ch];
+    const float c8 = -8.f * 1.4426950408889634f * softplusf(-p.lru_lambda[dir * 1024 + ch]);
 #pragma unroll
     for (int mt = 0; mt < 2; ++mt)
 #pragma unroll
-      for (int reg = 0; reg < 16; ++reg) { const int row = th * 64 + mt * 32 + crow(reg, hh);
-        const float rg = sigm(acc[0][mt][reg] + brg), ig = sigm(acc[1][mt][reg] + big);
-        const float a = __expf(sp8 * rg);
-        const float om = (1.f - a) * (1.f + a);
-        const float uv = bf1(*(const bf16_t*)(sU + row * 256 + (((chl >> 3) ^ (row & 15)) << 4) + (chl & 7) * 2));
-        acc[0][mt][reg] = a; acc[1][mt][reg] = __builtin_amdgcn_sqrtf(om) * ig * uv; }
+      for (int reg = 0; reg < 16; ++reg) {
+        const float rg = frcp(1.f + __builtin_amdgcn_exp2f(__builtin_fmaf(acc[0][mt][reg], -1.4426950408889634f, nbr)));
+        const float ig = frcp(1.f + __builtin_amdgcn_exp2f(__builtin_fmaf(acc[1][mt][reg], -1.4426950408889634f, nbi)));
+        const float a = __builtin_amdgcn_exp2f(c8 * rg);
+        const float om = __builtin_fmaf(-a, a, 1.f);
+        acc[0][mt][reg] = a; acc[1][mt][reg] = __builtin_amdgcn_sqrtf(om) * ig * uacc[mt][reg]; }
     __builtin_amdgcn_sched_barrier(0);
     float GA[8], GB[8], OA[8], OB[8];
 #pragma unroll
@@ -508,6 +696,7 @@
     }
   };
   const int nkt = Tk >> 6;
+  if (wave >= 4) __builtin_amdgcn_s_setprio(1);
   Stg gA, gB;
   ld_tile(0, gA); ld_tile(1, gB); st_tile(lds, gA); st_tile(lds + 32768, gB);
   ld_tile(2, gA); ld_tile(3, gB);
@@ -517,10 +706,10 @@
   mrun = rowmax(sc);
   int o0 = 0, o1 = 32768, o2 = 65536;
   auto step = [&](int kt, Stg& g) {
+    f32x16 sn[2];
+    compute_S(lds + o1, sn);
     st_tile(lds + o2, g);
     { const int kt4 = (kt + 4 < nkt) ? kt + 4 : nkt - 1; ld_tile(kt4, g); }
-    f32x16 sn[2];
-    compute_S(lds + o1, sn);
     softmax_pv(lds + o0, sc);
     const float mx = rowmax(sn);
     if (__any(mx > mrun + 8.f)) {
@@ -540,6 +729,7 @@
   for (; kt + 1 < nkt - 1; kt += 2) { step(kt, gA); step(kt + 1, gB); }
   if (kt < nkt - 1) step(kt, gA);
   softmax_pv(lds + o0, sc);
+  if (wave >= 4) __builtin_amdgcn_s_setprio(0);
   __syncthreads();
   const float lam = lambda_full(p, lane);
   const float ltot = xsum32(lsum);
@@ -590,33 +780,46 @@
   for (int u = blockIdx.x; u < 1280; u += G) lru_unit<true>(p, u, wv);
 }
 
+struct SchedOut {
+  const bf16_t* att; const bf16_t* lru; const bf16_t* woutT; int G, c;
+  DI bool next(int i, pg8::Unit& u) const {
+    const int L = i * G + c; if (L >= 640) return false;
+    const int kh = L / 320, t = L % 320; u.pm = t >> 2; u.pn = t & 3; u.type = kh;
+    u.a = (const char*)((kh ? lru : att) + (size_t)u.pm * 256 * 1024); u.b = (const char*)(woutT + (size_t)kh * 1024 * 1024 + (size_t)u.pn * 256 * 1024);
+    return true; }
+  DI void a_ready(const pg8::Unit&) const {}
+  DI void done(const pg8::Unit&) const {}
+};
+struct EpiOut {
+  static constexpr bool PERM = true, AFTER_DRAIN = false;
+  bf16_t* o2a; bf16_t* o2b;
+  DI void operator()(const f32x4 (&acc)[2][2][4][2], const pg8::Unit& u, int wr, int wc, int fr, int fq) const {
+#pragma unroll
+    for (int ai = 0; ai < 2; ++ai)
+#pragma unroll
+      for (int m = 0; m < 4; ++m) { const int tok = u.pm * 256 + 128 * ai + 64 * wr + 16 * m + fr;
+#pragma unroll
+        for (int bj = 0; bj < 2; ++bj) { const int col = u.pn * 256 + 128 * bj + 32 * wc + 8 * fq;
+          if (u.type) *(u32x4*)(o2b + (size_t)tok * 1024 + col) = pack8(acc[ai][bj][m][0], acc[ai][bj][m][1]);
+          else *(u32x4*)(o2a + (size_t)tok * 1024 + col) = pack8(acc[ai][bj][m][0], acc[ai][bj][m][1]); } }
+  }
+};
 DI void phase5(const Params& p, int wv) {
-  TID_DECL const int wr = wave >> 2, wc = wave & 3, r = lane & 31, hh = lane >> 5;
-  const bool xmap = gridDim.x == 256;
-  for (int i = 0; i < (xmap ? 3 : (640 + (int)gridDim.x - 1) / (int)gridDim.x); ++i) {
-    const int u = blockIdx.x + i * gridDim.x;
-    int tm, tn;
-    if (xmap) { const int x = blockIdx.x & 7, j = blockIdx.x >> 3, s = i * 8 + x; if (s >= 20) break; tm = s * 8 + (j >> 2); tn = j & 3; }
-    else { if (u >= 640) break; tm = u >> 2; tn = u & 3; }
-    const int m0 = tm * 128, n0 = tn * 256;
-    f32x16 acc[2][2];
-    gemm_tile<2>(p.gatt, p.glru, 1024, p.woutT, 2048, 2048, m0, n0, acc, wv);
-#pragma unroll
-    for (int mt = 0; mt < 2; ++mt)
-#pragma unroll
-      for (int nt = 0; nt < 2; ++nt)
-#pragma unroll
-        for (int reg = 0; reg < 16; ++reg) p.o2[(size_t)(m0 + wr * 64 + mt * 32 + crow(reg, hh)) * 1024 + n0 + wc * 64 + nt * 32 + r] = acc[mt][nt][reg];
-  }
+  TID_DECL
+  SchedOut S{p.gatt, p.glru, p.woutT, (int)gridDim.x, (int)blockIdx.x};
+  EpiOut E{(bf16_t*)p.o2b, (bf16_t*)p.o2b + (size_t)NTOK * 1024};
+  pg8::gemm_phase<EpiOut, SchedOut, true, true>((PG8_LAS unsigned char*)lds, 1024, S, E, tid, wave);
 }
 
 DI void phase6(const Params& p, int wv) {
   TID_DECL
+#pragma unroll 2
   for (int u = blockIdx.x; u < NTOK / NWAVE; u += gridDim.x) {
-    const int tok = u * NWAVE + wave; const float* x = xrow(p, tok); const float* md = p.mod + modidx(tok) * 3072 + 2048; const float* o = p.o2 + (size_t)tok * 1024;
+    const int tok = u * NWAVE + wave; const float* x = xrow(p, tok); const float* md = p.mod + modidx(tok) * 3072 + 2048; const bf16_t* o = (const bf16_t*)p.o2b + (size_t)tok * 1024; const bf16_t* ob = o + (size_t)NTOK * 1024;
     f32x4 ov[4]; float ss = 0.f;
 #pragma unroll
-    for (int i = 0; i < 4; ++i) { ov[i] = *(const f32x4*)(o + lane * 4 + 256 * i); ss += ov[i][0] * ov[i][0] + ov[i][1] * ov[i][1] + ov[i][2] * ov[i][2] + ov[i][3] * ov[i][3]; }
+    for (int i = 0; i < 4; ++i) { const u32x2 wa = *(const u32x2*)(o + lane * 4 + 256 * i), wb = *(const u32x2*)(ob + lane * 4 + 256 * i);
+      ov[i] = (f32x4){bflo(wa.x) + bflo(wb.x), bfhi(wa.x) + bfhi(wb.x), bflo(wa.y) + bflo(wb.y), bfhi(wa.y) + bfhi(wb.y)}; ss += ov[i][0] * ov[i][0] + ov[i][1] * ov[i][1] + ov[i][2] * ov[i][2] + ov[i][3] * ov[i][3]; }
 #pragma unroll
     for (int s = 32; s >= 1; s >>= 1) ss += __shfl_xor(ss, s);
     const float rstd = rsqrtf(ss * (1.f / 1024.f) + EPSF);
@@ -638,7 +841,6 @@
 #define XB_TOPGEN   3392
 #define XCD_BAR_WORDS 3456
 #define XB_SPIN_CAP (1u << 20)
-__shared__ uint4 xb_words;
 DI unsigned xb_ld(unsigned* p) { return __hip_atomic_load(p, __ATOMIC_RELAXED, __HIP_MEMORY_SCOPE_AGENT); }
 DI unsigned xb_add(unsigned* p, unsigned v) { return __hip_atomic_fetch_add(p, v, __ATOMIC_RELAXED, __HIP_MEMORY_SCOPE_AGENT); }
 DI unsigned xb_xcc_id() { return (unsigned)__builtin_amdgcn_s_getreg((3 << 11) | 20) & 0xFu; }
@@ -661,7 +863,7 @@
   asm volatile("s_waitcnt vmcnt(0)" ::: "memory");
   __syncthreads();
   if (leader) {
-    volatile unsigned* st = (volatile unsigned*)&xb_words;
+    volatile unsigned* st = (volatile unsigned*)(lds + 131072);
     const unsigned x = xb_xcc_id();
     __builtin_amdgcn_s_waitcnt(0);
     unsigned nloc = st[0], nx = st[1];
@@ -692,7 +894,7 @@
   const int wv = __builtin_amdgcn_readfirstlane((int)(threadIdx.x >> 6));
   const bool leader = (wv == 0) && (lane_id() == 0);
   if (hi - lo > 1) {
-    if (leader) { xb_words = make_uint4(0u, 0u, 0u, 0u); (void)xb_add(&p.bar[XB_XCNT(xb_xcc_id())], 1u); }
+    if (leader) { *(uint4*)(lds + 131072) = make_uint4(0u, 0u, 0u, 0u); (void)xb_add(&p.bar[XB_XCNT(xb_xcc_id())], 1u); }
     __syncthreads();
   }
   if (lo <= 0 && hi > 0) phase0(p, wv);
@@ -743,6 +945,7 @@
   p.agg = (float*)take((size_t)2 * 320 * 2048 * 4);
   p.carry = (float*)take((size_t)2 * 320 * 1024 * 4);
   p.o2 = (float*)d_out;
+  p.o2b = (float*)p.Kc;
   p.bar = (unsigned*)take(XCD_BAR_WORDS * 4);
   if (off > ws_size) { fprintf(stderr, "workspace too small: need %zu have %zu\n", off, ws_size); return; }
 #if MULTI_LAUNCH
```

After: 1.192 ms. -12.4%, faster.
